# Kernel optimization log

Measured on AMD Instinct MI355X. Metric: run time of the kernel, lower is better.

## Reference

```python
"""Hybrid decoder trunk: interleaved token mixers with a shared squared-ReLU channel mixer design.

Layer i uses token mixer (i mod 2): 0 -> LongNet-style dilated sliding-window attention
(three (window, dilation) head groups merged by their softmax denominators), 1 -> MoBA-style
block-sparse attention (top-3 fully-past blocks chosen by q . mean(k) plus the causal own block).
Every layer: h += Mixer(RMSNorm(h)); h += SqReLU-MLP(RMSNorm(h)).
Both attention mixers use per-head QK RMSNorm and add a T5 relative-position bias taken from one
table shared by all layers.

Inputs: x (BATCH, SEQ, D_MODEL) float32 plus parameters (see setup_inputs).
Output: (BATCH, SEQ, D_MODEL).
"""
import math
import jax, jax.numpy as jnp
from jax import lax

D_MODEL = 1024
BATCH = 4
SEQ = 4096
DEPTH = 2

HEAD_DIM = 64
N_MIXERS = 2
DSW_GROUPS = ((128, 1), (512, 4), (2048, 16))
DSW_N_GROUPS = len(DSW_GROUPS)
DSW_HEADS_PER_GROUP = D_MODEL // (2 * HEAD_DIM)
DSW_HEADS = DSW_N_GROUPS * DSW_HEADS_PER_GROUP
DSW_OUT_WIDTH = DSW_HEADS_PER_GROUP * HEAD_DIM
MOBA_HEADS = D_MODEL // HEAD_DIM
MOBA_BLOCK = 256
MOBA_TOPK = 3
MOBA_Q_CHUNK = 32
D_FF = 4 * D_MODEL
REL_BUCKETS = 32
REL_MAX_DISTANCE = 2048
BIAS_HEADS = max(DSW_HEADS, MOBA_HEADS)

N_A_LAYERS = (DEPTH + 1) // 2
N_B_LAYERS = DEPTH // 2
EPS = 1e-6
NEG = -1e30
SCALE = HEAD_DIM ** -0.5


def rmsnorm(x, g):
    xf = x.astype(jnp.float32)
    y = xf * lax.rsqrt(jnp.mean(xf * xf, axis=-1, keepdims=True) + EPS)
    return (y * g.astype(jnp.float32)).astype(x.dtype)


def t5_bucket(dist):
    """Unidirectional T5 bucket of (query_pos - key_pos), int32 -> int32 in [0, REL_BUCKETS)."""
    n = jnp.maximum(dist, 0)
    max_exact = REL_BUCKETS // 2
    nf = jnp.maximum(n, 1).astype(jnp.float32)
    large = max_exact + (jnp.log(nf / max_exact) / math.log(REL_MAX_DISTANCE / max_exact)
                         * (REL_BUCKETS - max_exact)).astype(jnp.int32)
    large = jnp.minimum(large, REL_BUCKETS - 1)
    return jnp.where(n < max_exact, n, large)


def softmax_attend(logits, v, eq):
    """Stable softmax over last axis (float32); returns (normalised output, log-sum-exp)."""
    m = jnp.max(logits, axis=-1, keepdims=True)
    p = jnp.exp(logits - m)
    den = jnp.sum(p, axis=-1, keepdims=True)
    o = jnp.einsum(eq, p / den, v.astype(jnp.float32))
    return o, (m + jnp.log(den))[..., 0]


def dsw_group(q, k, v, rel_bias, col0, window, dilation):
    """Causal dilated sliding window: query t attends to t - dilation*i, i = 0..window/dilation.
    q, k, v: (B, H, S, hd). Returns o (B, H, S, hd) f32 and lse (B, H, S) f32."""
    B, H, S, hd = q.shape
    n = window // dilation
    blk = n
    L = S // dilation
    nb = -(-L // blk)
    Lp = nb * blk

    def to_sub(t):
        t = t.reshape(B, H, L, dilation, hd).transpose(0, 1, 3, 2, 4)
        return jnp.pad(t, ((0, 0), (0, 0), (0, 0), (0, Lp - L), (0, 0)))

    def band(t):
        t = jnp.pad(t, ((0, 0), (0, 0), (0, 0), (blk, 0), (0, 0))).reshape(B, H, dilation, nb + 1, blk, hd)
        return jnp.concatenate([t[:, :, :, :-1], t[:, :, :, 1:]], axis=4)

    qs, ks, vs = to_sub(q), to_sub(k), to_sub(v)
    qb = qs.reshape(B, H, dilation, nb, blk, hd)
    kb, vb = band(ks), band(vs)
    logits = jnp.einsum('bhrnid,bhrnjd->bhrnij', qb, kb, preferred_element_type=jnp.float32) * SCALE

    i = jnp.arange(blk)[:, None]
    j = jnp.arange(2 * blk)[None, :]
    dist = blk + i - j
    in_band = (dist >= 0) & (dist <= n)
    first = (jnp.arange(nb) == 0)[:, None, None] & (j < blk)[None]
    mask = in_band[None] & ~first
    bias = rel_bias[t5_bucket(dist * dilation)][..., col0:col0 + H].transpose(2, 0, 1)
    logits = jnp.where(mask[None, None, None], logits + bias[None, :, None, None], NEG)

    o, lse = softmax_attend(logits, vb, 'bhrnij,bhrnjd->bhrnid')
    o = o.reshape(B, H, dilation, Lp, hd)[:, :, :, :L].transpose(0, 1, 3, 2, 4).reshape(B, H, S, hd)
    lse = lse.reshape(B, H, dilation, Lp)[..., :L].transpose(0, 1, 3, 2).reshape(B, H, S)
    return o, lse


def dsw_mixer(h, w_qkv, q_gain, k_gain, w_o, rel_bias):
    B, S, _ = h.shape
    G, Hg = DSW_N_GROUPS, DSW_HEADS_PER_GROUP
    qkv = (h @ w_qkv).reshape(B, S, 3, G, Hg, HEAD_DIM)
    q = rmsnorm(qkv[:, :, 0], q_gain)
    k = rmsnorm(qkv[:, :, 1], k_gain)
    v = qkv[:, :, 2]
    outs, lses = [], []
    for g, (window, dilation) in enumerate(DSW_GROUPS):
        o, lse = dsw_group(q[:, :, g].transpose(0, 2, 1, 3), k[:, :, g].transpose(0, 2, 1, 3),
                           v[:, :, g].transpose(0, 2, 1, 3), rel_bias, g * Hg, window, dilation)
        outs.append(o)
        lses.append(lse)
    wts = jax.nn.softmax(jnp.stack(lses), axis=0)
    o = jnp.einsum('gbhs,gbhsd->bshd', wts, jnp.stack(outs)).reshape(B, S, DSW_OUT_WIDTH)
    return o.astype(h.dtype) @ w_o


def gather_blocks(blocks, idx):
    """blocks (B, H, N, blk, hd), idx (B, H, M) -> (B, H, M, blk, hd)."""
    return jax.vmap(jax.vmap(lambda bl, ix: bl[ix]))(blocks, idx)


def moba_mixer(h, w_qkv, q_gain, k_gain, w_o, rel_bias):
    B, S, _ = h.shape
    H, hd, blk = MOBA_HEADS, HEAD_DIM, MOBA_BLOCK
    qkv = (h @ w_qkv).reshape(B, S, 3, H, hd)
    q = rmsnorm(qkv[:, :, 0], q_gain).transpose(0, 2, 1, 3)
    k = rmsnorm(qkv[:, :, 1], k_gain).transpose(0, 2, 1, 3)
    v = qkv[:, :, 2].transpose(0, 2, 1, 3)
    nblk = -(-S // blk)
    Sp = nblk * blk
    pad = ((0, 0), (0, 0), (0, Sp - S), (0, 0))
    q, k, v = jnp.pad(q, pad), jnp.pad(k, pad), jnp.pad(v, pad)
    qb = q.reshape(B, H, nblk, blk, hd)
    kb = k.reshape(B, H, nblk, blk, hd)
    vb = v.reshape(B, H, nblk, blk, hd)
    pos = jnp.arange(Sp)
    qblk = pos // blk
    table_h = rel_bias[:, :H].T

    ii = jnp.arange(blk)
    own_bias = table_h[:, t5_bucket(ii[:, None] - ii[None, :])]
    lo = jnp.einsum('bhnid,bhnjd->bhnij', qb, kb, preferred_element_type=jnp.float32) * SCALE
    lo = jnp.where(ii[:, None] >= ii[None, :], lo + own_bias[None, :, None], NEG)
    o_own, lse_own = softmax_attend(lo, vb, 'bhnij,bhnjd->bhnid')
    o_own = o_own.reshape(B, H, Sp, hd)
    lse_own = lse_own.reshape(B, H, Sp)

    kmean = jnp.mean(kb.astype(jnp.float32), axis=3)
    gate = jnp.einsum('bhsd,bhnd->bhsn', q.astype(jnp.float32), kmean)
    past = jnp.arange(nblk)[None, :] < qblk[:, None]
    gate = jnp.where(past, gate, -jnp.inf)
    topk = min(MOBA_TOPK, nblk)
    _, sel = lax.top_k(gate, topk)
    sel_valid = sel < qblk[:, None]

    C = MOBA_Q_CHUNK
    nC = Sp // C

    def chunk(t):
        return jnp.moveaxis(t.reshape(B, H, nC, C, *t.shape[3:]), 2, 0)

    jj = jnp.arange(blk)
    head_ix = jnp.arange(H)[None, :, None, None]

    def attend(args):
        qc, selc, validc, posc = args
        flat = selc.reshape(B, H, C * topk)
        kg = gather_blocks(kb, flat).reshape(B, H, C, topk * blk, hd)
        vg = gather_blocks(vb, flat).reshape(B, H, C, topk * blk, hd)
        logits = jnp.einsum('bhcd,bhckd->bhck', qc, kg, preferred_element_type=jnp.float32) * SCALE
        kpos = (selc[..., None] * blk + jj).reshape(B, H, C, topk * blk)
        bias = table_h[head_ix, t5_bucket(posc[None, None, :, None] - kpos)]
        valid = jnp.repeat(validc, blk, axis=-1)
        logits = jnp.where(valid, logits + bias, NEG)
        return softmax_attend(logits, vg, 'bhck,bhckd->bhcd')

    o_sel, lse_sel = lax.map(attend, (chunk(q), chunk(sel), chunk(sel_valid), pos.reshape(nC, C)))
    o_sel = jnp.moveaxis(o_sel, 0, 2).reshape(B, H, Sp, hd)
    lse_sel = jnp.moveaxis(lse_sel, 0, 2).reshape(B, H, Sp)

    lse = jnp.logaddexp(lse_own, lse_sel)
    o = jnp.exp(lse_own - lse)[..., None] * o_own + jnp.exp(lse_sel - lse)[..., None] * o_sel
    o = o[:, :, :S].transpose(0, 2, 1, 3).reshape(B, S, H * hd)
    return o.astype(h.dtype) @ w_o


def sq_relu_mlp(h, w1, w2):
    return jnp.square(jax.nn.relu(h @ w1)) @ w2


def setup_inputs(seed: int = 0) -> dict:
    key = jax.random.key(seed)
    ks = jax.random.split(key, 16)
    D = D_MODEL
    nrm = lambda k, shape, s: jax.random.normal(k, shape, jnp.float32) * s
    a_qkv_cols = 3 * DSW_HEADS * HEAD_DIM
    b_qkv_cols = 3 * MOBA_HEADS * HEAD_DIM
    return {
        "x": nrm(ks[0], (BATCH, SEQ, D), 1.0),
        "rel_bias": nrm(ks[1], (REL_BUCKETS, BIAS_HEADS), 0.3),
        "norm_mix": 1.0 + nrm(ks[2], (DEPTH, D), 0.02),
        "norm_ffn": 1.0 + nrm(ks[3], (DEPTH, D), 0.02),
        "a_w_qkv": nrm(ks[4], (N_A_LAYERS, D, a_qkv_cols), D ** -0.5),
        "a_q_gain": 1.0 + nrm(ks[5], (N_A_LAYERS, HEAD_DIM), 0.02),
        "a_k_gain": 1.0 + nrm(ks[6], (N_A_LAYERS, HEAD_DIM), 0.02),
        "a_w_o": nrm(ks[7], (N_A_LAYERS, DSW_OUT_WIDTH, D), DSW_OUT_WIDTH ** -0.5),
        "b_w_qkv": nrm(ks[8], (N_B_LAYERS, D, b_qkv_cols), D ** -0.5),
        "b_q_gain": 1.0 + nrm(ks[9], (N_B_LAYERS, HEAD_DIM), 0.02),
        "b_k_gain": 1.0 + nrm(ks[10], (N_B_LAYERS, HEAD_DIM), 0.02),
        "b_w_o": nrm(ks[11], (N_B_LAYERS, MOBA_HEADS * HEAD_DIM, D), (MOBA_HEADS * HEAD_DIM) ** -0.5),
        "ffn_w1": nrm(ks[12], (DEPTH, D, D_FF), D ** -0.5),
        "ffn_w2": nrm(ks[13], (DEPTH, D_FF, D), 0.5 * D_FF ** -0.5),
    }


def reference(x, rel_bias, norm_mix, norm_ffn, a_w_qkv, a_q_gain, a_k_gain, a_w_o,
              b_w_qkv, b_q_gain, b_k_gain, b_w_o, ffn_w1, ffn_w2):
    h = x
    for i in range(DEPTH):
        u = rmsnorm(h, norm_mix[i])
        li = i // N_MIXERS
        if i % N_MIXERS == 0:
            h = h + dsw_mixer(u, a_w_qkv[li], a_q_gain[li], a_k_gain[li], a_w_o[li], rel_bias)
        else:
            h = h + moba_mixer(u, b_w_qkv[li], b_q_gain[li], b_k_gain[li], b_w_o[li], rel_bias)
        h = h + sq_relu_mlp(rmsnorm(h, norm_ffn[i]), ffn_w1[i], ffn_w2[i])
    return h
```

## Files before the change

### kernel.hip

```cpp
#include <hip/hip_runtime.h>
#include <cstdio>
#include <cstdint>

#define LAS __attribute__((address_space(3)))
#define GAS __attribute__((address_space(1)))
typedef unsigned short bf16_t;
typedef short bf16x8 __attribute__((ext_vector_type(8)));
typedef short s16x4 __attribute__((ext_vector_type(4)));
typedef float f32x4 __attribute__((ext_vector_type(4)));
typedef float f32x2 __attribute__((ext_vector_type(2)));
typedef float f32x16 __attribute__((ext_vector_type(16)));
typedef unsigned u32x4 __attribute__((ext_vector_type(4)));
typedef unsigned u32x2 __attribute__((ext_vector_type(2)));
typedef __bf16 bf16x2_t __attribute__((ext_vector_type(2)));

constexpr int BATCH = 4, SEQ = 4096, DM = 1024, MTOK = BATCH * SEQ, FF = 4096, HD = 64;
constexpr int NQKV0 = 4608, NO0 = 512, NQKV1 = 3072, NO1 = 1024;
constexpr float EPS = 1e-6f, LOG2E = 1.4426950408889634f, QSCALE = 0.125f * LOG2E, NEGV = -1e30f;
constexpr int TBLB_N = 4352, TBLA_N = 640, TOFF = 255;

__device__ __forceinline__ unsigned cvtpk(float lo, float hi) { f32x2 v = {lo, hi}; bf16x2_t b = __builtin_convertvector(v, bf16x2_t); return __builtin_bit_cast(unsigned, b); }
__device__ __forceinline__ float bf2f(unsigned short h) { return __builtin_bit_cast(float, (unsigned)h << 16); }
__device__ __forceinline__ float rsq(float x) { return __builtin_amdgcn_rsqf(x); }

namespace pg8 {
constexpr int BM = 256, BK = 64, HALF = 128, HTB = HALF * BK * 2, STAGE_BYTES = 8 * HTB, NXCD = 8, WGM = 4;
__host__ __device__ __forceinline__ int lds_byte(int r, int c) { const int st = (r >> 4) * 2 + (c >> 5), rr = r & 15, cc = c & 31, ob = rr * 64 + cc * 2; return st * 1024 + (ob ^ (((ob >> 9) & 1) << 5)); }
__host__ __device__ __forceinline__ void stage_rc(int b, int& R, int& C) { const int st = b / 1024, sb = b % 1024, swz = sb ^ (((sb >> 9) & 1) << 5); R = (st >> 1) * 16 + swz / 64; C = (st & 1) * 32 + (swz % 64) / 2; }
__host__ __device__ __forceinline__ int perm32(int rho) { const int n = rho >> 4, i = rho & 15; return 8 * (i >> 2) + 4 * n + (i & 3); }
struct Unit { int pm, pn; };
struct Gemm { const bf16_t* A; const bf16_t* Bt; int M, N, K; };
struct StaticOrder {
    int nM, nN, nwg, G, c;
    __host__ __device__ void init(int M, int N, int G_, int c_) { nM = M / BM; nN = N / BM; nwg = nM * nN; G = G_; c = c_; }
    __host__ __device__ bool next(int i, Unit& u) const {
        const long L = (long)i * G + c; if (L >= nwg) return false;
        int wgid = (int)L; { const int q = nwg / NXCD, r = nwg % NXCD, xcd = wgid % NXCD, off = wgid / NXCD; wgid = (xcd < r ? xcd * (q + 1) : r * (q + 1) + (xcd - r) * q) + off; }
        const int nig = WGM * nN, gid = wgid / nig, fm = gid * WGM, gsz = (nM - fm) < WGM ? (nM - fm) : WGM;
        u.pm = fm + ((wgid % nig) % gsz); u.pn = (wgid % nig) / gsz; return true;
    }
};

struct EpiQKV {
    static constexpr bool PERM = true, AFTER_DRAIN = false;
    int layer; const float* ssp; const float* gq; const float* gk; bf16_t* dst; float* kmp;
    __device__ __forceinline__ void operator()(const f32x4 (&acc)[2][2][4][2], const Unit& u, int wr, int wc, int fr, int fq) const {
        const int pn = u.pn, pm = u.pm; int kind, hh, g = 0;
        if (layer == 0) { kind = pn / 6; const int rem = pn % 6; g = rem >> 1; hh = (rem & 1) * 4 + wc; } else { kind = pn >> 2; hh = (pn & 3) * 4 + wc; }
        f32x4 gv[2][2]; const float* gp = (kind == 0) ? gq : gk;
#pragma unroll
        for (int bj = 0; bj < 2; ++bj)
#pragma unroll
            for (int n = 0; n < 2; ++n) gv[bj][n] = *(const f32x4*)(gp + 32 * bj + 8 * fq + 4 * n);
        f32x4 cs[2][2];
#pragma unroll
        for (int bj = 0; bj < 2; ++bj)
#pragma unroll
            for (int n = 0; n < 2; ++n) cs[bj][n] = (f32x4){0.f, 0.f, 0.f, 0.f};
        const bool km = (layer == 1 && kind == 1);
#pragma unroll
        for (int ai = 0; ai < 2; ++ai)
#pragma unroll
            for (int m = 0; m < 4; ++m) {
                const int row = pm * BM + ai * HALF + wr * 64 + m * 16 + fr;
                const f32x4 pv = *(const f32x4*)(ssp + (size_t)row * 4);
                const float r = rsq(((pv[0] + pv[1]) + (pv[2] + pv[3])) * (1.f / 1024.f) + EPS);
                f32x4 v[2][2];
#pragma unroll
                for (int bj = 0; bj < 2; ++bj)
#pragma unroll
                    for (int n = 0; n < 2; ++n) v[bj][n] = acc[ai][bj][m][n] * r;
                if (kind < 2) {
                    float s = 0.f;
#pragma unroll
                    for (int bj = 0; bj < 2; ++bj)
#pragma unroll
                        for (int n = 0; n < 2; ++n) { const f32x4 x = v[bj][n]; s += (x[0] * x[0] + x[1] * x[1]) + (x[2] * x[2] + x[3] * x[3]); }
                    s += __shfl_xor(s, 16); s += __shfl_xor(s, 32);
                    float rn = rsq(s * (1.f / 64.f) + EPS); if (kind == 0) rn *= QSCALE;
#pragma unroll
                    for (int bj = 0; bj < 2; ++bj)
#pragma unroll
                        for (int n = 0; n < 2; ++n) { v[bj][n] = v[bj][n] * rn * gv[bj][n]; if (km) cs[bj][n] += v[bj][n]; }
                }
                const int b = row >> 12, t = row & 4095; size_t off;
                if (layer == 0) { const int sh = 2 * g, c = t & ((1 << sh) - 1), l = t >> sh;
                    off = (size_t)(kind * 3 + g) * ((size_t)MTOK * 512) + ((((size_t)((b << sh) + c)) * 8 + hh) * (size_t)(4096 >> sh) + l) * 64; }
                else off = (size_t)kind * ((size_t)MTOK * 1024) + (((size_t)b * 16 + hh) * 4096 + t) * 64;
                bf16_t* p = dst + off + 8 * fq;
#pragma unroll
                for (int bj = 0; bj < 2; ++bj) { u32x4 w; w.x = cvtpk(v[bj][0][0], v[bj][0][1]); w.y = cvtpk(v[bj][0][2], v[bj][0][3]); w.z = cvtpk(v[bj][1][0], v[bj][1][1]); w.w = cvtpk(v[bj][1][2], v[bj][1][3]);
                    *(u32x4*)(p + 32 * bj) = w; }
            }
        if (km) {
#pragma unroll
            for (int bj = 0; bj < 2; ++bj)
#pragma unroll
                for (int n = 0; n < 2; ++n)
#pragma unroll
                    for (int e = 0; e < 4; ++e) { float x = cs[bj][n][e]; x += __shfl_xor(x, 1); x += __shfl_xor(x, 2); x += __shfl_xor(x, 4); x += __shfl_xor(x, 8); cs[bj][n][e] = x; }
            if (fr == 0) { const int b = pm >> 4, nb = pm & 15; float* kp = kmp + ((((size_t)wr * BATCH + b) * 16 + nb) * 16 + hh) * 64 + 8 * fq;
#pragma unroll
                for (int bj = 0; bj < 2; ++bj)
#pragma unroll
                    for (int n = 0; n < 2; ++n) *(f32x4*)(kp + 32 * bj + 4 * n) = cs[bj][n]; }
        }
    }
};
struct EpiUp {
    static constexpr bool PERM = true, AFTER_DRAIN = false;
    const float* ssp; bf16_t* H;
    __device__ __forceinline__ void operator()(const f32x4 (&acc)[2][2][4][2], const Unit& u, int wr, int wc, int fr, int fq) const {
#pragma unroll
        for (int ai = 0; ai < 2; ++ai)
#pragma unroll
            for (int m = 0; m < 4; ++m) {
                const int row = u.pm * BM + ai * HALF + wr * 64 + m * 16 + fr;
                const f32x4 pv = *(const f32x4*)(ssp + (size_t)row * 4);
                const float r = rsq(((pv[0] + pv[1]) + (pv[2] + pv[3])) * (1.f / 1024.f) + EPS);
                bf16_t* rowp = H + (size_t)row * FF + u.pn * BM + wc * 32 + 8 * fq;
#pragma unroll
                for (int bj = 0; bj < 2; ++bj) { f32x4 v0 = acc[ai][bj][m][0] * r, v1 = acc[ai][bj][m][1] * r;
#pragma unroll
                    for (int e = 0; e < 4; ++e) { const float a = fmaxf(v0[e], 0.f), b = fmaxf(v1[e], 0.f); v0[e] = a * a; v1[e] = b * b; }
                    u32x4 w; w.x = cvtpk(v0[0], v0[1]); w.y = cvtpk(v0[2], v0[3]); w.z = cvtpk(v1[0], v1[1]); w.w = cvtpk(v1[2], v1[3]);
                    *(u32x4*)(rowp + bj * HALF) = w; }
            }
    }
};
template <int MODE> struct EpiRes {
    static constexpr bool PERM = true, AFTER_DRAIN = true;
    const float* basef; float* out; bf16_t* hb; float* ssp;
    __device__ __forceinline__ void fused(f32x4 (&acc)[2][2][4][2], const Unit& u, int wr, int wc, int fr, int fq, LAS unsigned char* lds, int wid, int lane) const {
        LAS float* P = (LAS float*)lds;
        const int col0 = u.pn * BM + wc * 32 + 8 * fq;
#pragma unroll
        for (int ai = 0; ai < 2; ++ai)
#pragma unroll
            for (int m = 0; m < 4; ++m) {
                const int rl = ai * HALF + wr * 64 + m * 16 + fr; const size_t off = (size_t)(u.pm * BM + rl) * DM + col0; float s = 0.f;
                f32x4 bv[2][2];
#pragma unroll
                for (int bj = 0; bj < 2; ++bj) {
                    if (MODE == 0) { bv[bj][0] = *(const f32x4*)(basef + off + bj * HALF); bv[bj][1] = *(const f32x4*)(basef + off + bj * HALF + 4); }
                    else { const u32x4 w = *(const u32x4*)(hb + off + bj * HALF);
                        bv[bj][0] = (f32x4){__builtin_bit_cast(float, w.x << 16), __builtin_bit_cast(float, w.x & 0xffff0000u), __builtin_bit_cast(float, w.y << 16), __builtin_bit_cast(float, w.y & 0xffff0000u)};
                        bv[bj][1] = (f32x4){__builtin_bit_cast(float, w.z << 16), __builtin_bit_cast(float, w.z & 0xffff0000u), __builtin_bit_cast(float, w.w << 16), __builtin_bit_cast(float, w.w & 0xffff0000u)}; } }
#pragma unroll
                for (int bj = 0; bj < 2; ++bj) { const f32x4 h0 = bv[bj][0] + acc[ai][bj][m][0], h1 = bv[bj][1] + acc[ai][bj][m][1];
                    if (MODE == 2) { *(f32x4*)(out + off + bj * HALF) = h0; *(f32x4*)(out + off + bj * HALF + 4) = h1; }
                    else { u32x4 w; w.x = cvtpk(h0[0], h0[1]); w.y = cvtpk(h0[2], h0[3]); w.z = cvtpk(h1[0], h1[1]); w.w = cvtpk(h1[2], h1[3]); *(u32x4*)(hb + off + bj * HALF) = w;
                        s += ((h0[0] * h0[0] + h0[1] * h0[1]) + (h0[2] * h0[2] + h0[3] * h0[3])) + ((h1[0] * h1[0] + h1[1] * h1[1]) + (h1[2] * h1[2] + h1[3] * h1[3])); } }
                if (MODE != 2) { s += __shfl_xor(s, 16); s += __shfl_xor(s, 32); if (fq == 0) P[rl * 4 + wc] = s; }
                asm volatile("" ::: "memory");
            }
        if (MODE != 2) {
            asm volatile("s_waitcnt lgkmcnt(0)" ::: "memory"); __builtin_amdgcn_s_barrier(); asm volatile("" ::: "memory");
            const int t = wid * 64 + lane;
            if (t < 256) { const f32x4 p = *(const LAS f32x4*)(P + t * 4); ssp[(size_t)(u.pm * BM + t) * 4 + u.pn] = (p[0] + p[1]) + (p[2] + p[3]); }
        }
    }
};

template <class Epi, class Sched, bool ALIGN_EPI = false, bool SP2 = false>
__device__ __forceinline__ void gemm_phase(LAS unsigned char* lds, const Gemm g, const Sched& S, const Epi& E) {
    const int tid = threadIdx.x, wid = __builtin_amdgcn_readfirstlane(tid >> 6), lane = tid & 63, wr = wid >> 2, wc = wid & 3, fr = lane & 15, fq = lane >> 4;
    const int K = g.K, nt = K / BK;
    unsigned voffA[2], voffB[2];
#pragma unroll
    for (int i = 0; i < 2; ++i) { int R, C; stage_rc(tid * 16 + i * 8192, R, C); const int Rb = Epi::PERM ? ((R & ~31) + perm32(R & 31)) : R;
        voffA[i] = (unsigned)(R * K + C) * 2u; voffB[i] = (unsigned)(Rb * K + C) * 2u; }
    const size_t kstep = (size_t)(BK * 2);
    const size_t hstep = (size_t)HALF * K * 2;
    const size_t tstep = 2 * hstep;
    const unsigned ldsw = (unsigned)wid * 1024u;
    const int aoff = lds_byte(wr * 64 + fr, fq * 8), boff = lds_byte(wc * 32 + fr, fq * 8);
#define PG8_SA(b, h) (((b) * 2 + (h)) * HTB)
#define PG8_SB(b, h) ((4 + (b) * 2 + (h)) * HTB)
#define PG8_STAGE(bufoff, gbase, voff) do { _Pragma("unroll") for (int _i = 0; _i < 2; ++_i) \
        __builtin_amdgcn_global_load_lds((const unsigned*)((const char*)(gbase) + (voff)[_i]), (LAS unsigned*)(lds + (bufoff) + ldsw + _i * 8192), 16, 0, 0); } while (0)
#define PG8_LDA(dst, b, h) do { _Pragma("unroll") for (int m = 0; m < 4; ++m) _Pragma("unroll") for (int k = 0; k < 2; ++k) dst[m][k] = *(const LAS bf16x8*)(lds + PG8_SA(b, h) + aoff + m * 2048 + k * 1024); } while (0)
#define PG8_LDB(dst, b, h) do { _Pragma("unroll") for (int n = 0; n < 2; ++n) _Pragma("unroll") for (int k = 0; k < 2; ++k) dst[n][k] = *(const LAS bf16x8*)(lds + PG8_SB(b, h) + boff + n * 2048 + k * 1024); } while (0)
#define PG8_MMA(ai, bj, At, Bt) do { __builtin_amdgcn_s_setprio(1); _Pragma("unroll") for (int m = 0; m < 4; ++m) _Pragma("unroll") for (int n = 0; n < 2; ++n) _Pragma("unroll") for (int k = 0; k < 2; ++k) \
        acc[ai][bj][m][n] = __builtin_amdgcn_mfma_f32_16x16x32_bf16(Bt[n][k], At[m][k], acc[ai][bj][m][n], 0, 0, 0); __builtin_amdgcn_s_setprio(0); } while (0)
#define PG8_WAIT_V(n) asm volatile("s_waitcnt vmcnt(" #n ")" ::: "memory")
#define PG8_WAIT_L(n) asm volatile("s_waitcnt lgkmcnt(" #n ")" ::: "memory")
#define PG8_BAR __builtin_amdgcn_s_barrier()
#define PG8_SCHED __builtin_amdgcn_sched_barrier(0)
    Unit cur, nxt; int ui = 0;
    if (!S.next(0, cur)) return;
    f32x4 acc[2][2][4][2];
#pragma unroll
    for (int a = 0; a < 2; ++a)
#pragma unroll
        for (int b = 0; b < 2; ++b)
#pragma unroll
            for (int m = 0; m < 4; ++m)
#pragma unroll
                for (int n = 0; n < 2; ++n) acc[a][b][m][n] = (f32x4){0.f, 0.f, 0.f, 0.f};
    bf16x8 At[4][2], B0[2][2], B1[2][2];
    const char* cA = (const char*)g.A + (size_t)cur.pm * tstep; const char* cB = (const char*)g.Bt + (size_t)cur.pn * tstep;
    if constexpr (SP2) {
        PG8_STAGE(PG8_SB(0, 0), cB, voffB); PG8_STAGE(PG8_SB(0, 1), cB + hstep, voffB); PG8_STAGE(PG8_SA(0, 0), cA, voffA); PG8_STAGE(PG8_SA(0, 1), cA + hstep, voffA);
        if (wr == 1) PG8_BAR;
        PG8_WAIT_V(2); PG8_BAR;
        PG8_STAGE(PG8_SB(1, 0), cB + kstep, voffB); PG8_STAGE(PG8_SA(1, 0), cA + kstep, voffA); PG8_STAGE(PG8_SB(1, 1), cB + hstep + kstep, voffB);
        PG8_WAIT_V(6); PG8_BAR;
    } else {
        PG8_STAGE(PG8_SB(0, 0), cB, voffB); PG8_STAGE(PG8_SA(0, 0), cA, voffA); PG8_STAGE(PG8_SB(0, 1), cB + hstep, voffB); PG8_STAGE(PG8_SA(0, 1), cA + hstep, voffA);
        if (wr == 1) PG8_BAR;
        PG8_WAIT_V(4); PG8_BAR;
        PG8_STAGE(PG8_SB(1, 0), cB + kstep, voffB); PG8_STAGE(PG8_SA(1, 0), cA + kstep, voffA); PG8_STAGE(PG8_SB(1, 1), cB + hstep + kstep, voffB);
        PG8_WAIT_V(6); PG8_BAR;
    }
    for (;;) {
        const bool has_next = S.next(ui + 1, nxt);
        const char* nA = has_next ? (const char*)g.A + (size_t)nxt.pm * tstep : cA; const char* nB = has_next ? (const char*)g.Bt + (size_t)nxt.pn * tstep : cB;
        for (int t = 0; t < nt; t += 2) {
            const bool last = (t == nt - 2);
            const char* a1 = cA + (size_t)(t + 1) * kstep;
            const char* a2 = last ? nA : cA + (size_t)(t + 2) * kstep; const char* b2 = last ? nB : cB + (size_t)(t + 2) * kstep;
            const char* a3 = a2 + kstep; const char* b3 = b2 + kstep;
            if constexpr (SP2) {
            PG8_LDB(B0, 0, 0); PG8_LDB(B1, 0, 1); PG8_SCHED; PG8_LDA(At, 0, 0); PG8_STAGE(PG8_SA(1, 1), a1 + hstep, voffA);
            PG8_WAIT_V(8); PG8_WAIT_L(0); PG8_BAR; PG8_MMA(0, 0, At, B0); PG8_MMA(0, 1, At, B1); PG8_BAR; PG8_SCHED;
            PG8_LDA(At, 0, 1); PG8_STAGE(PG8_SB(0, 0), b2, voffB); PG8_STAGE(PG8_SB(0, 1), b2 + hstep, voffB); PG8_STAGE(PG8_SA(0, 0), a2, voffA);
            PG8_WAIT_V(8); PG8_WAIT_L(0); PG8_BAR; PG8_MMA(1, 0, At, B0); PG8_MMA(1, 1, At, B1); PG8_BAR; PG8_SCHED;
            PG8_LDB(B0, 1, 0); PG8_LDB(B1, 1, 1); PG8_SCHED; PG8_LDA(At, 1, 0); PG8_STAGE(PG8_SA(0, 1), a2 + hstep, voffA);
            PG8_WAIT_V(8); PG8_WAIT_L(0); PG8_BAR; PG8_MMA(0, 0, At, B0); PG8_MMA(0, 1, At, B1); PG8_BAR; PG8_SCHED;
            PG8_LDA(At, 1, 1); PG8_STAGE(PG8_SB(1, 0), b3, voffB); PG8_STAGE(PG8_SB(1, 1), b3 + hstep, voffB); PG8_STAGE(PG8_SA(1, 0), a3, voffA);
            PG8_WAIT_V(8); PG8_WAIT_L(0); PG8_BAR; PG8_MMA(1, 0, At, B0); PG8_MMA(1, 1, At, B1); PG8_BAR; PG8_SCHED;
            } else {
            PG8_LDB(B0, 0, 0); PG8_SCHED; PG8_LDA(At, 0, 0); PG8_STAGE(PG8_SA(1, 1), a1 + hstep, voffA);
            PG8_WAIT_L(8); PG8_BAR; PG8_WAIT_L(0); PG8_MMA(0, 0, At, B0); PG8_BAR; PG8_SCHED;
            PG8_LDB(B1, 0, 1); PG8_STAGE(PG8_SB(0, 0), b2, voffB);
            PG8_BAR; PG8_WAIT_L(0); PG8_MMA(0, 1, At, B1); PG8_BAR;
            PG8_LDA(At, 0, 1); PG8_STAGE(PG8_SA(0, 0), a2, voffA);
            PG8_BAR; PG8_WAIT_L(0); PG8_MMA(1, 0, At, B0); PG8_BAR; PG8_SCHED;
            PG8_STAGE(PG8_SB(0, 1), b2 + hstep, voffB);
            PG8_WAIT_V(6); PG8_BAR; PG8_MMA(1, 1, At, B1); PG8_BAR;
            PG8_LDB(B0, 1, 0); PG8_SCHED; PG8_LDA(At, 1, 0); PG8_STAGE(PG8_SA(0, 1), a2 + hstep, voffA);
            PG8_WAIT_L(8); PG8_BAR; PG8_WAIT_L(0); PG8_MMA(0, 0, At, B0); PG8_BAR; PG8_SCHED;
            PG8_LDB(B1, 1, 1); PG8_STAGE(PG8_SB(1, 0), b3, voffB);
            PG8_BAR; PG8_WAIT_L(0); PG8_MMA(0, 1, At, B1); PG8_BAR;
            PG8_LDA(At, 1, 1); PG8_STAGE(PG8_SA(1, 0), a3, voffA);
            PG8_BAR; PG8_WAIT_L(0); PG8_MMA(1, 0, At, B0); PG8_BAR; PG8_SCHED;
            PG8_STAGE(PG8_SB(1, 1), b3 + hstep, voffB);
            PG8_WAIT_V(6); PG8_BAR; PG8_MMA(1, 1, At, B1); PG8_BAR;
            }
        }
        if constexpr (ALIGN_EPI) { if (wr == 0) PG8_BAR; }
        if constexpr (!Epi::AFTER_DRAIN) { E(acc, cur, wr, wc, fr, fq); }
        if (!has_next) break;
#pragma unroll
        for (int a = 0; a < 2; ++a)
#pragma unroll
            for (int b = 0; b < 2; ++b)
#pragma unroll
                for (int m = 0; m < 4; ++m)
#pragma unroll
                    for (int n = 0; n < 2; ++n) acc[a][b][m][n] = (f32x4){0.f, 0.f, 0.f, 0.f};
        cur = nxt; cA = nA; cB = nB; ++ui;
        if constexpr (ALIGN_EPI) { if (wr == 1) PG8_BAR; }
    }
    PG8_WAIT_V(0);
    if constexpr (!ALIGN_EPI) { if (wr == 0) PG8_BAR; }
    PG8_BAR;
    if constexpr (Epi::AFTER_DRAIN) { E.fused(acc, cur, wr, wc, fr, fq, lds, wid, lane); }
#undef PG8_SA
#undef PG8_SB
#undef PG8_STAGE
#undef PG8_LDA
#undef PG8_LDB
#undef PG8_MMA
#undef PG8_WAIT_V
#undef PG8_WAIT_L
#undef PG8_BAR
#undef PG8_SCHED
}
}

namespace att {
constexpr int KB_OFF = 0, VB_OFF = 32768, TBL_OFF = 65536, OST_OFF = 68608, WS_OFF = OST_OFF + 8 * 4096, LDS_END = WS_OFF + 8 * 128;
__device__ __forceinline__ int crow(int r, int hi) { return (r & 3) + 8 * (r >> 2) + 4 * hi; }
#define ATT_WAIT_BAR() asm volatile("s_waitcnt vmcnt(0) lgkmcnt(0)\n\ts_barrier" ::: "memory")
__device__ __forceinline__ void glds16(const void* gsrc, unsigned lds_dst) { unsigned keep;
    asm volatile("s_mov_b32 %0, m0\n\ts_mov_b32 m0, %2\n\ts_nop 0\n\tglobal_load_lds_dwordx4 %1, off\n\ts_mov_b32 m0, %0" : "=&s"(keep) : "v"(gsrc), "s"(lds_dst) : "memory"); }

struct StreamDesc {
    const bf16_t* Q; const bf16_t* K; const bf16_t* V;
    int i0, R;
    const float* tblg;
    bf16_t* O; int o_row0, o_rstride;
    float* L;
};
constexpr int S_KB = 0, S_VB = 49152, S_TBL = 98304, S_OST = 101376, S_WS = S_OST + 8 * 4096, S_END = S_WS + 8 * 128;
__device__ __forceinline__ void stream(LAS unsigned char* lds, const StreamDesc& U) {
    const int tid = threadIdx.x, lane = tid & 63, r32 = lane & 31, hi = lane >> 5; const int wid = __builtin_amdgcn_readfirstlane(tid >> 6);
    LAS float* tbl = (LAS float*)(lds + S_TBL);
    { int t_ = tid; asm volatile("" : "+v"(t_));
      for (int i = t_; i < TBLA_N / 4; i += 512) ((LAS f32x4*)tbl)[i] = ((const f32x4*)U.tblg)[i]; }
    const unsigned lds0 = (unsigned)(uintptr_t)lds;
#define ATT_DMA(t) do { int l_ = lane; asm volatile("" : "+v"(l_)); const int sl_ = (t) % 6; \
        glds16(U.K + (size_t)l_ * 64 + wid * 8 + (size_t)(t) * 4096, (unsigned)__builtin_amdgcn_readfirstlane((int)(lds0 + S_KB + sl_ * 8192 + wid * 1024))); \
        glds16(U.V + (size_t)(16 * (wid & 3) + (l_ >> 2)) * 64 + (wid >> 2) * 32 + (l_ & 3) * 8 + (size_t)(t) * 4096, (unsigned)__builtin_amdgcn_readfirstlane((int)(lds0 + S_VB + sl_ * 8192 + wid * 1024))); } while (0)
    const int t_first = (U.i0 >> 1) - 2 > 0 ? (U.i0 >> 1) - 2 : 0, t_last = (U.i0 >> 1) + 4 * U.R - 1;
    int r = 0;
    int qt = U.i0 + wid;
    bf16x8 qr[4], qn[4];
#pragma unroll
    for (int d0 = 0; d0 < 4; ++d0) { qr[d0] = *(const bf16x8*)(U.Q + (size_t)(qt * 32 + r32) * 64 + d0 * 16 + hi * 8);
        qn[d0] = *(const bf16x8*)(U.Q + (size_t)((U.R > 1 ? qt + 8 : qt) * 32 + r32) * 64 + d0 * 16 + hi * 8); }
    ATT_DMA(t_first); ATT_DMA(t_first + 1);
    f32x16 o[2], ol; o[0] = (f32x16){0.f, 0.f, 0.f, 0.f, 0.f, 0.f, 0.f, 0.f, 0.f, 0.f, 0.f, 0.f, 0.f, 0.f, 0.f, 0.f}; o[1] = o[0]; ol = o[0];
    const int vb0 = (int)(unsigned)(uintptr_t)(lds + S_VB) + ((lane >> 4) & 1) * 32 + (lane & 3) * 8 + (4 * hi + ((lane & 15) >> 2)) * 64;
    const bf16x8 ones = {0x3F80, 0x3F80, 0x3F80, 0x3F80, 0x3F80, 0x3F80, 0x3F80, 0x3F80};
    LAS bf16_t* stg = (LAS bf16_t*)(lds + S_OST) + wid * 2048;
    LAS float* wsl = (LAS float*)(lds + S_WS) + wid * 32;
    ATT_WAIT_BAR();
#define ST_TILEH(tt, H0, H1) do { const int kbase_ = (tt) * 64, qrow_ = qt * 32 + r32, sl_ = (tt) % 6; \
        const LAS float* tp_ = tbl + (383 - (qrow_ - kbase_) + 4 * hi); f32x16 p0, p1; \
        _Pragma("unroll") for (int rr = 0; rr < 16; ++rr) { const int cc = (rr & 3) + 8 * (rr >> 2); if (H0) p0[rr] = tp_[cc]; if (H1) p1[rr] = tp_[cc + 32]; } \
        const LAS unsigned char* kb_ = lds + S_KB + sl_ * 8192 + hi * 1024 + r32 * 16; \
        _Pragma("unroll") for (int d0 = 0; d0 < 4; ++d0) { \
            if (H0) { const bf16x8 kf0_ = *(const LAS bf16x8*)(kb_ + d0 * 2048); p0 = __builtin_amdgcn_mfma_f32_32x32x16_bf16(kf0_, qr[d0], p0, 0, 0, 0); } \
            if (H1) { const bf16x8 kf1_ = *(const LAS bf16x8*)(kb_ + d0 * 2048 + 512); p1 = __builtin_amdgcn_mfma_f32_32x32x16_bf16(kf1_, qr[d0], p1, 0, 0, 0); } } \
        _Pragma("unroll") for (int rr = 0; rr < 16; ++rr) { if (H0) p0[rr] = __builtin_amdgcn_exp2f(p0[rr]); if (H1) p1[rr] = __builtin_amdgcn_exp2f(p1[rr]); } \
        u32x4 pw[4]; \
        _Pragma("unroll") for (int k = 0; k < 2; ++k) { \
            if (H0) pw[k] = (u32x4){cvtpk(p0[8 * k], p0[8 * k + 1]), cvtpk(p0[8 * k + 2], p0[8 * k + 3]), cvtpk(p0[8 * k + 4], p0[8 * k + 5]), cvtpk(p0[8 * k + 6], p0[8 * k + 7])}; \
            if (H1) pw[2 + k] = (u32x4){cvtpk(p1[8 * k], p1[8 * k + 1]), cvtpk(p1[8 * k + 2], p1[8 * k + 3]), cvtpk(p1[8 * k + 4], p1[8 * k + 5]), cvtpk(p1[8 * k + 6], p1[8 * k + 7])}; } \
        _Pragma("unroll") for (int ks = (H0) ? 0 : 2; ks < ((H1) ? 4 : 2); ++ks) ol = __builtin_amdgcn_mfma_f32_32x32x16_bf16(__builtin_bit_cast(bf16x8, pw[ks]), ones, ol, 0, 0, 0); \
        const int vb_ = vb0 + sl_ * 8192; \
        _Pragma("unroll") for (int d0 = 0; d0 < 2; ++d0) { s16x4 vlo[4], vhi[4]; \
            _Pragma("unroll") for (int ks = (H0) ? 0 : 2; ks < ((H1) ? 4 : 2); ++ks) { vlo[ks] = __builtin_bit_cast(s16x4, __builtin_amdgcn_ds_read_tr16_b64_v4i16((LAS s16x4*)(uintptr_t)(unsigned)(vb_ + d0 * 4096 + ks * 1024))); \
                                                             vhi[ks] = __builtin_bit_cast(s16x4, __builtin_amdgcn_ds_read_tr16_b64_v4i16((LAS s16x4*)(uintptr_t)(unsigned)(vb_ + d0 * 4096 + ks * 1024 + 512))); } \
            _Pragma("unroll") for (int ks = (H0) ? 0 : 2; ks < ((H1) ? 4 : 2); ++ks) { const bf16x8 vf = (bf16x8){vlo[ks][0], vlo[ks][1], vlo[ks][2], vlo[ks][3], vhi[ks][0], vhi[ks][1], vhi[ks][2], vhi[ks][3]}; \
                o[d0] = __builtin_amdgcn_mfma_f32_32x32x16_bf16(__builtin_bit_cast(bf16x8, pw[ks]), vf, o[d0], 0, 0, 0); } } } while (0)
#define ST_TILE(tt) ST_TILEH(tt, true, true)
    int pend_qt = -1;
#define ST_FLUSH() do { if (pend_qt >= 0) { \
        { const float lv = wsl[r32]; float* lp = U.L + (size_t)(U.o_row0 + (pend_qt * 32 + r32) * U.o_rstride) * 8; if (hi == 0) *lp = lv; } \
        _Pragma("unroll") for (int i = 0; i < 4; ++i) { const int row = i * 8 + (lane >> 3), ch = lane & 7; const u32x4 v = *(const LAS u32x4*)(stg + row * 64 + ch * 8); \
            *(u32x4*)(U.O + (size_t)(U.o_row0 + (pend_qt * 32 + row) * U.o_rstride) * 512 + ch * 8) = v; } \
        if (r + 1 < U.R) { _Pragma("unroll") for (int d0 = 0; d0 < 4; ++d0) qn[d0] = *(const bf16x8*)(U.Q + (size_t)((qt + 8) * 32 + r32) * 64 + d0 * 16 + hi * 8); } \
        pend_qt = -1; } } while (0)
    for (int t = t_first; t < t_last; t += 2) {
        if (t + 2 < t_last) { ATT_DMA(t + 2); ATT_DMA(t + 3); }
        ST_FLUSH();
        if (r < U.R) {
            const int wend = qt >> 1;
            const bool a0 = (t >= wend - 2) && (t <= wend), a1 = (t + 1 >= wend - 2) && (t + 1 <= wend);
            const bool odd = qt & 1;
            if (a0 && a1) {
                if (t == wend - 2) { if (odd) { ST_TILEH(t, false, true); ST_TILE(t + 1); } else { ST_TILE(t); ST_TILE(t + 1); } }
                else { if (!odd) { ST_TILE(t); ST_TILEH(t + 1, true, false); } else { ST_TILE(t); ST_TILE(t + 1); } } }
            else if (a0) { if (!odd && t == wend) ST_TILEH(t, true, false); else ST_TILE(t); }
            else if (a1) { if (odd && t + 1 == wend - 2) ST_TILEH(t + 1, false, true); else ST_TILE(t + 1); }
            if (wend == t || wend == t + 1) {
#pragma unroll
                for (int rr = 0; rr < 16; ++rr) { const int orow = crow(rr, hi);
#pragma unroll
                    for (int d0 = 0; d0 < 2; ++d0) stg[orow * 64 + d0 * 32 + r32] = (bf16_t)(cvtpk(o[d0][rr], 0.f) & 0xffffu);
                    if (r32 == 0) wsl[orow] = ol[rr]; }
                pend_qt = qt; ++r; qt += 8;
                o[0] = (f32x16){0.f, 0.f, 0.f, 0.f, 0.f, 0.f, 0.f, 0.f, 0.f, 0.f, 0.f, 0.f, 0.f, 0.f, 0.f, 0.f}; o[1] = o[0]; ol = o[0];
#pragma unroll
                for (int d0 = 0; d0 < 4; ++d0) qr[d0] = qn[d0];
            }
        }
        ATT_WAIT_BAR();
    }
    ST_FLUSH();
    asm volatile("s_waitcnt vmcnt(0)" ::: "memory");
#undef ST_FLUSH
#undef ATT_DMA
#undef ST_TILE
#undef ST_TILEH
}

constexpr int D_KB = 0, D_VB = 32768, D_TBL = 65536, D_KM = 82944, D_OST = 91136, D_END = D_OST + 8 * 4096;
__device__ __forceinline__ void moba_pair(LAS unsigned char* lds, int p, const bf16_t* Qs, const bf16_t* Ks, const bf16_t* Vs, const float* tblg, const float* kmp0, const float* kmp1, bf16_t* O) {
    const int tid = threadIdx.x, lane = tid & 63, r32 = lane & 31, hi = lane >> 5; const int wid = __builtin_amdgcn_readfirstlane(tid >> 6);
    LAS float* tbl = (LAS float*)(lds + D_TBL);
    const int qbA = 2 * p, qbB = 2 * p + 1, NT = 8 * p + 8, NTA = 8 * p + 4;
    const unsigned lds0 = (unsigned)(uintptr_t)lds;
#define MD_DMA(t) do { int l_ = lane; asm volatile("" : "+v"(l_)); \
        glds16(Ks + (size_t)l_ * 64 + wid * 8 + (size_t)(t) * 4096, (unsigned)__builtin_amdgcn_readfirstlane((int)(lds0 + D_KB + ((t) & 3) * 8192 + wid * 1024))); \
        glds16(Vs + (size_t)(16 * (wid & 3) + (l_ >> 2)) * 64 + (wid >> 2) * 32 + (l_ & 3) * 8 + (size_t)(t) * 4096, (unsigned)__builtin_amdgcn_readfirstlane((int)(lds0 + D_VB + ((t) & 3) * 8192 + wid * 1024))); } while (0)
    for (int i = tid; i < TBLB_N / 4; i += 512) ((LAS f32x4*)tbl)[i] = ((const f32x4*)tblg)[i];
    {   LAS bf16_t* kmh = (LAS bf16_t*)(lds + D_KM); LAS bf16_t* kml = kmh + 32 * 64;
        for (int i = tid; i < 32 * 64; i += 512) { const int j = i >> 6, d = i & 63; float x = 0.f;
            if (j < qbB) x = (kmp0[(size_t)j * 1024 + d] + kmp1[(size_t)j * 1024 + d]) * (1.f / 256.f);
            const unsigned hb = cvtpk(x, 0.f) & 0xffffu; const float xl = x - bf2f((unsigned short)hb);
            kmh[i] = (bf16_t)hb; kml[i] = (bf16_t)(cvtpk(xl, 0.f) & 0xffffu); } }
    const int qt = (wid < 4) ? wid : 11 - wid;
    const int qrowA = qbA * 256 + qt * 32 + r32, qrowB = qrowA + 256;
    bf16x8 qrA[4], qrB[4];
#pragma unroll
    for (int d0 = 0; d0 < 4; ++d0) { qrA[d0] = *(const bf16x8*)(Qs + (size_t)qrowA * 64 + d0 * 16 + hi * 8); qrB[d0] = *(const bf16x8*)(Qs + (size_t)qrowB * 64 + d0 * 16 + hi * 8); }
    MD_DMA(0); MD_DMA(1);
    ATT_WAIT_BAR();
    MD_DMA(2);
    unsigned selA = 0u, selB = 0u;
#define MD_GATE(SEL, QR, QB) do { f32x16 g0 = {0.f, 0.f, 0.f, 0.f, 0.f, 0.f, 0.f, 0.f, 0.f, 0.f, 0.f, 0.f, 0.f, 0.f, 0.f, 0.f}; \
        const LAS unsigned char* kb_ = lds + D_KM + r32 * 128 + hi * 16; \
        _Pragma("unroll") for (int d0 = 0; d0 < 4; ++d0) { const bf16x8 ah = *(const LAS bf16x8*)(kb_ + d0 * 32), al = *(const LAS bf16x8*)(kb_ + 4096 + d0 * 32); \
            g0 = __builtin_amdgcn_mfma_f32_32x32x16_bf16(ah, QR[d0], g0, 0, 0, 0); g0 = __builtin_amdgcn_mfma_f32_32x32x16_bf16(al, QR[d0], g0, 0, 0, 0); } \
        float gt[16]; \
        _Pragma("unroll") for (int r = 0; r < 8; ++r) { const float mine = g0[r], oth = __shfl_xor(mine, 32); const int jm = (r & 3) + 8 * (r >> 2); gt[jm] = hi ? oth : mine; gt[jm + 4] = hi ? mine : oth; } \
        _Pragma("unroll") for (int rep = 0; rep < 3; ++rep) { float best = -__builtin_inff(); int bi = -1; \
            _Pragma("unroll") for (int j = 0; j < 16; ++j) { const bool ok = (j < (QB)) && !((SEL >> j) & 1u) && (gt[j] > best); if (ok) { best = gt[j]; bi = j; } } \
            if (bi >= 0) SEL |= 1u << bi; } \
        SEL |= 1u << (QB); } while (0)
    MD_GATE(selA, qrA, qbA);
    MD_GATE(selB, qrB, qbB);
    LAS unsigned char* qal = lds + D_OST + wid * 4096 + lane * 16;
#pragma unroll
    for (int d0 = 0; d0 < 4; ++d0) *(LAS bf16x8*)(qal + d0 * 1024) = qrA[d0];
#define QA(d0) (*(const LAS bf16x8*)(qal + (d0) * 1024))
#define QB_(d0) qrB[d0]
    const int vb0 = (int)(unsigned)(uintptr_t)(lds + D_VB) + ((lane >> 4) & 1) * 32 + (lane & 3) * 8 + (4 * hi + ((lane & 15) >> 2)) * 64;
    f32x16 oA[2], oB[2]; float olA = 0.f, olB = 0.f; oA[0] = (f32x16){0.f, 0.f, 0.f, 0.f, 0.f, 0.f, 0.f, 0.f, 0.f, 0.f, 0.f, 0.f, 0.f, 0.f, 0.f, 0.f}; oA[1] = oA[0]; oB[0] = oA[0]; oB[1] = oA[0];
#define MD_QK(P0, P1, SEL, QROW, QR, t) do { const int kb_ = 64 * (t); const bool sel_ = (SEL >> ((t) >> 2)) & 1u; \
        const int base_ = sel_ ? (4095 - (QROW - kb_) + 4 * hi) : (4096 + 4 * hi); const LAS float* tp_ = tbl + base_; \
        _Pragma("unroll") for (int r = 0; r < 16; ++r) { const int cc = (r & 3) + 8 * (r >> 2); P0[r] = tp_[cc]; P1[r] = tp_[cc + 32]; } \
        const LAS unsigned char* kq_ = lds + D_KB + ((t) & 3) * 8192 + hi * 1024 + r32 * 16; \
        _Pragma("unroll") for (int d0 = 0; d0 < 4; ++d0) { const bf16x8 kf0_ = *(const LAS bf16x8*)(kq_ + d0 * 2048), kf1_ = *(const LAS bf16x8*)(kq_ + d0 * 2048 + 512); \
            const bf16x8 qf_ = QR(d0); P0 = __builtin_amdgcn_mfma_f32_32x32x16_bf16(kf0_, qf_, P0, 0, 0, 0); P1 = __builtin_amdgcn_mfma_f32_32x32x16_bf16(kf1_, qf_, P1, 0, 0, 0); } } while (0)
#define MD_EXP(PW, P0, P1, OL) do { float s_ = 0.f; \
        _Pragma("unroll") for (int r = 0; r < 16; ++r) { P0[r] = __builtin_amdgcn_exp2f(P0[r]); P1[r] = __builtin_amdgcn_exp2f(P1[r]); s_ += P0[r] + P1[r]; } OL += s_; \
        _Pragma("unroll") for (int k = 0; k < 2; ++k) { PW[k] = (u32x4){cvtpk(P0[8 * k], P0[8 * k + 1]), cvtpk(P0[8 * k + 2], P0[8 * k + 3]), cvtpk(P0[8 * k + 4], P0[8 * k + 5]), cvtpk(P0[8 * k + 6], P0[8 * k + 7])}; \
            PW[2 + k] = (u32x4){cvtpk(P1[8 * k], P1[8 * k + 1]), cvtpk(P1[8 * k + 2], P1[8 * k + 3]), cvtpk(P1[8 * k + 4], P1[8 * k + 5]), cvtpk(P1[8 * k + 6], P1[8 * k + 7])}; } } while (0)
#define MD_PV(OO, PW, t) do { const int vb_ = vb0 + ((t) & 3) * 8192; \
        _Pragma("unroll") for (int d0 = 0; d0 < 2; ++d0) { s16x4 vlo[4], vhi[4]; \
            _Pragma("unroll") for (int ks = 0; ks < 4; ++ks) { vlo[ks] = __builtin_bit_cast(s16x4, __builtin_amdgcn_ds_read_tr16_b64_v4i16((LAS s16x4*)(uintptr_t)(unsigned)(vb_ + d0 * 4096 + ks * 1024))); \
                                                             vhi[ks] = __builtin_bit_cast(s16x4, __builtin_amdgcn_ds_read_tr16_b64_v4i16((LAS s16x4*)(uintptr_t)(unsigned)(vb_ + d0 * 4096 + ks * 1024 + 512))); } \
            _Pragma("unroll") for (int ks = 0; ks < 4; ++ks) { const bf16x8 vf = (bf16x8){vlo[ks][0], vlo[ks][1], vlo[ks][2], vlo[ks][3], vhi[ks][0], vhi[ks][1], vhi[ks][2], vhi[ks][3]}; \
                OO[d0] = __builtin_amdgcn_mfma_f32_32x32x16_bf16(__builtin_bit_cast(bf16x8, PW[ks]), vf, OO[d0], 0, 0, 0); } } } while (0)
#define MD_SB() __builtin_amdgcn_sched_barrier(0)
    for (int t = 0; t < NT; ++t) {
        const bool dma = (t + 3 < NT);
        if (dma) MD_DMA(t + 3);
        const bool needA = (t < NTA) && (t - 8 * p <= (qt >> 1)), needB = (t < NTA) || (t - NTA <= (qt >> 1));
        if (needA) {
            f32x16 a0, a1, b0, b1; u32x4 pwa[4], pwb[4];
            { const int kb_ = 64 * t; const bool sa_ = (selA >> (t >> 2)) & 1u, sb_ = (selB >> (t >> 2)) & 1u;
              const LAS float* ta_ = tbl + (sa_ ? (4095 - (qrowA - kb_) + 4 * hi) : (4096 + 4 * hi)); const LAS float* tb_ = tbl + (sb_ ? (4095 - (qrowB - kb_) + 4 * hi) : (4096 + 4 * hi));
#pragma unroll
              for (int r = 0; r < 16; ++r) { const int cc = (r & 3) + 8 * (r >> 2); a0[r] = ta_[cc]; a1[r] = ta_[cc + 32]; b0[r] = tb_[cc]; b1[r] = tb_[cc + 32]; }
              const LAS unsigned char* kq_ = lds + D_KB + (t & 3) * 8192 + hi * 1024 + r32 * 16;
#pragma unroll
              for (int d0 = 0; d0 < 4; ++d0) { const bf16x8 kf0_ = *(const LAS bf16x8*)(kq_ + d0 * 2048), kf1_ = *(const LAS bf16x8*)(kq_ + d0 * 2048 + 512); const bf16x8 qa_ = QA(d0), qb_ = qrB[d0];
                  a0 = __builtin_amdgcn_mfma_f32_32x32x16_bf16(kf0_, qa_, a0, 0, 0, 0); a1 = __builtin_amdgcn_mfma_f32_32x32x16_bf16(kf1_, qa_, a1, 0, 0, 0);
                  b0 = __builtin_amdgcn_mfma_f32_32x32x16_bf16(kf0_, qb_, b0, 0, 0, 0); b1 = __builtin_amdgcn_mfma_f32_32x32x16_bf16(kf1_, qb_, b1, 0, 0, 0); } }
            MD_EXP(pwa, a0, a1, olA); MD_EXP(pwb, b0, b1, olB);
            { const int vb_ = vb0 + (t & 3) * 8192;
#pragma unroll
              for (int d0 = 0; d0 < 2; ++d0) { s16x4 vlo[4], vhi[4];
#pragma unroll
                  for (int ks = 0; ks < 4; ++ks) { vlo[ks] = __builtin_bit_cast(s16x4, __builtin_amdgcn_ds_read_tr16_b64_v4i16((LAS s16x4*)(uintptr_t)(unsigned)(vb_ + d0 * 4096 + ks * 1024)));
                                                   vhi[ks] = __builtin_bit_cast(s16x4, __builtin_amdgcn_ds_read_tr16_b64_v4i16((LAS s16x4*)(uintptr_t)(unsigned)(vb_ + d0 * 4096 + ks * 1024 + 512))); }
#pragma unroll
                  for (int ks = 0; ks < 4; ++ks) { const bf16x8 vf = (bf16x8){vlo[ks][0], vlo[ks][1], vlo[ks][2], vlo[ks][3], vhi[ks][0], vhi[ks][1], vhi[ks][2], vhi[ks][3]};
                      oA[d0] = __builtin_amdgcn_mfma_f32_32x32x16_bf16(__builtin_bit_cast(bf16x8, pwa[ks]), vf, oA[d0], 0, 0, 0);
                      oB[d0] = __builtin_amdgcn_mfma_f32_32x32x16_bf16(__builtin_bit_cast(bf16x8, pwb[ks]), vf, oB[d0], 0, 0, 0); } } }
        } else if (needB) {
            f32x16 b0, b1; u32x4 pwb[4];
            MD_QK(b0, b1, selB, qrowB, QB_, t); MD_EXP(pwb, b0, b1, olB); MD_PV(oB, pwb, t);
        }
        if (t + 3 < NT) asm volatile("s_waitcnt vmcnt(4) lgkmcnt(0)\n\ts_barrier" ::: "memory");
        else if (t + 2 < NT) asm volatile("s_waitcnt vmcnt(2) lgkmcnt(0)\n\ts_barrier" ::: "memory");
        else ATT_WAIT_BAR();
    }
    LAS bf16_t* stg = (LAS bf16_t*)(lds + D_OST) + wid * 2048;
    LAS float* wsf = (LAS float*)(lds + D_KM) + wid * 64;
#define MD_OUT(OO, OL, QB) do { { float l_ = OL + __shfl_xor(OL, 32); if (hi == 0) wsf[r32] = __builtin_amdgcn_rcpf(l_); } asm volatile("s_waitcnt lgkmcnt(0)" ::: "memory"); \
        _Pragma("unroll") for (int r = 0; r < 16; ++r) { const int orow = crow(r, hi); const float sc = wsf[orow]; \
            _Pragma("unroll") for (int d0 = 0; d0 < 2; ++d0) stg[orow * 64 + d0 * 32 + r32] = (bf16_t)(cvtpk(OO[d0][r] * sc, 0.f) & 0xffffu); } \
        asm volatile("s_waitcnt lgkmcnt(0)" ::: "memory"); \
        _Pragma("unroll") for (int i = 0; i < 4; ++i) { const int row = i * 8 + (lane >> 3), ch = lane & 7; const u32x4 v = *(const LAS u32x4*)(stg + row * 64 + ch * 8); \
            *(u32x4*)(O + (size_t)((QB) * 256 + qt * 32 + row) * 1024 + ch * 8) = v; } \
        asm volatile("s_waitcnt lgkmcnt(0)" ::: "memory"); } while (0)
    MD_OUT(oA, olA, qbA);
    MD_OUT(oB, olB, qbB);
    ATT_WAIT_BAR();
#undef MD_DMA
#undef MD_GATE
#undef MD_QK
#undef MD_EXP
#undef MD_PV
#undef MD_SB
#undef QA
#undef QB_
#undef MD_OUT
}
}

constexpr int NWAVES = 8;
#ifndef MK_N_LAUNCHES
#define MK_N_LAUNCHES 1
#endif
constexpr int N_LAUNCHES = MK_N_LAUNCHES, PER_PHASE = 12;
constexpr size_t MiB = 1u << 20;
constexpr size_t WS_CTL = 0, CTL_ZERO_BYTES = 32 * 1024;
constexpr size_t WS_SS = 1 * MiB;
constexpr size_t WS_KM = WS_SS + 512 * 1024;
constexpr size_t WS_TBLB = 2 * MiB;
constexpr size_t WS_TBLA = WS_TBLB + 512 * 1024;
constexpr size_t WS_LA = 3 * MiB;
constexpr size_t WS_W = 6 * MiB;
constexpr size_t W_QKV0 = WS_W, W_O0 = W_QKV0 + 9 * MiB, W_QKV1 = W_O0 + 1 * MiB, W_O1 = W_QKV1 + 6 * MiB, W_UP0 = W_O1 + 2 * MiB, W_UP1 = W_UP0 + 8 * MiB, W_DN0 = W_UP1 + 8 * MiB, W_DN1 = W_DN0 + 8 * MiB;
constexpr size_t WS_HB = 56 * MiB;
constexpr size_t WS_OG = 56 * MiB;
constexpr size_t WS_QKV = 104 * MiB;
constexpr size_t WS_O0 = 104 * MiB;
constexpr size_t WS_O1 = 200 * MiB;
constexpr size_t WS_H = 104 * MiB;
constexpr size_t WS_END = 256 * MiB;
static_assert(W_DN1 + 8 * MiB == WS_HB && WS_H + 128 * MiB <= WS_END && WS_QKV + 144 * MiB <= WS_END, "d_ws map");
constexpr int CW_BAR = 4096;
constexpr int RING_BYTES = 131072, LDS_BYTES = 163840, LDSCTL_OFF = LDS_BYTES - 512, MISC_OFF = LDSCTL_OFF + 320;
static_assert(att::S_END <= LDSCTL_OFF && att::D_END <= RING_BYTES, "attention LDS");

typedef GAS unsigned gu32;
#define RLX_AGENT __ATOMIC_RELAXED, __HIP_MEMORY_SCOPE_AGENT
#define XB_TMO      128
#define XB_XCNT(j)  (256  + 64 * (j))
#define XB_XSUB(j)  (1280 + 64 * (j))
#define XB_XGEN(j)  (2304 + 64 * (j))
#define XB_TOP      3328
#define XB_TOPGEN   3392
#define XCD_BAR_WORDS 3456
#define XB_SPIN_CAP (1u << 18)
__device__ __forceinline__ unsigned xb_ld(unsigned* p)              { return __hip_atomic_load(p, __ATOMIC_RELAXED, __HIP_MEMORY_SCOPE_AGENT); }
__device__ __forceinline__ unsigned xb_add(unsigned* p, unsigned v) { return __hip_atomic_fetch_add(p, v, __ATOMIC_RELAXED, __HIP_MEMORY_SCOPE_AGENT); }
__device__ __forceinline__ unsigned xb_xcc_id() { return (unsigned)__builtin_amdgcn_s_getreg((3 << 11) | 20) & 0xFu; }
#define XB_SPIN(cond, bar) do { unsigned _sp = 0; while (cond) { __builtin_amdgcn_s_sleep(1); \
    if ((++_sp & 255u) == 0u) { if (xb_ld(&(bar)[XB_TMO])) break; if (_sp > XB_SPIN_CAP) { atomicAdd(&(bar)[XB_TMO], 1u); break; } } } } while (0)
struct XcdBarrier { unsigned* bar; unsigned x; volatile LAS unsigned* st; };
__device__ __forceinline__ XcdBarrier xcd_barrier_post(unsigned* bar, volatile LAS unsigned* st) {
    XcdBarrier b; b.bar = bar; b.x = xb_xcc_id(); b.st = st;
    if (threadIdx.x == 0) (void)xb_add(&bar[XB_XCNT(b.x)], 1u);
    return b;
}
__device__ __forceinline__ void xcd_barrier_complete(unsigned* bar, unsigned x, unsigned& nloc, unsigned& nx) {
    const unsigned G = gridDim.x * gridDim.y * gridDim.z;
    unsigned sum, cnt, mine, sp = 0u;
    for (;;) {
        sum = 0u; cnt = 0u; mine = 0u;
#pragma unroll
        for (unsigned j = 0; j < 16; ++j) { const unsigned c = xb_ld(&bar[XB_XCNT(j)]); sum += c; cnt += (c > 0u) ? 1u : 0u; mine = (j == x) ? c : mine; }
        if (sum == G) break;
        __builtin_amdgcn_s_sleep(1);
        if ((++sp & 255u) == 0u) { if (xb_ld(&bar[XB_TMO])) break; if (sp > XB_SPIN_CAP) { atomicAdd(&bar[XB_TMO], 1u); break; } }
    }
    nloc = mine > 0u ? mine : 1u; nx = cnt > 0u ? cnt : 1u;
}
__device__ __forceinline__ void xcd_barrier(const XcdBarrier& b) {
    asm volatile("s_waitcnt vmcnt(0)" ::: "memory");
    __syncthreads();
    if (threadIdx.x == 0) {
        unsigned* bar = b.bar;
        __builtin_amdgcn_s_waitcnt(0);
        unsigned nloc = b.st[0], nx = b.st[1];
        if (nloc == 0u) { xcd_barrier_complete(bar, b.x, nloc, nx); b.st[0] = nloc; b.st[1] = nx; }
        const unsigned old = xb_add(&bar[XB_XSUB(b.x)], 1u);
        const unsigned gen = old / nloc;
        if (old + 1u == (gen + 1u) * nloc) {
            __builtin_amdgcn_fence(__ATOMIC_RELEASE, "agent");
            asm volatile("s_waitcnt vmcnt(0)" ::: "memory");
            const unsigned og = xb_add(&bar[XB_TOP], 1u);
            const unsigned tg = og / nx;
            if (og + 1u == (tg + 1u) * nx) xb_add(&bar[XB_TOPGEN], 1u);
            else XB_SPIN(xb_ld(&bar[XB_TOPGEN]) == tg, bar);
            __builtin_amdgcn_fence(__ATOMIC_ACQUIRE, "agent");
            xb_add(&bar[XB_XGEN(b.x)], 1u);
            asm volatile("s_waitcnt vmcnt(0)" ::: "memory");
        } else {
            XB_SPIN(xb_ld(&bar[XB_XGEN(b.x)]) == gen, bar);
            __builtin_amdgcn_fence(__ATOMIC_ACQUIRE, "agent");
            asm volatile("s_waitcnt vmcnt(0)" ::: "memory");
        }
    }
    __syncthreads();
}

__device__ __forceinline__ float wave_sum(float v) {
#pragma unroll
    for (int o = 1; o < 64; o <<= 1) v += __shfl_xor(v, o);
    return v;
}
__device__ __forceinline__ float wave_max(float v) {
#pragma unroll
    for (int o = 1; o < 64; o <<= 1) v = fmaxf(v, __shfl_xor(v, o));
    return v;
}
__device__ __forceinline__ void p0_transpose_item(const float* W, int K, int N, bf16_t* WT, const float* gain, bool perm, LAS float* scr, int item, int lane) {
    const int nblk = N / 32, kb = item / nblk, nb = item % nblk, k0 = 64 * kb, n0 = 32 * nb;
    const int kr = lane >> 3, c4 = (lane & 7) * 4;
    f32x4 v[8]; float gs[8];
#pragma unroll
    for (int i = 0; i < 8; ++i) { v[i] = *(const f32x4*)(W + (size_t)(k0 + 8 * i + kr) * N + n0 + c4); gs[i] = gain ? gain[k0 + 8 * i + kr] : 1.f; }
#pragma unroll
    for (int i = 0; i < 8; ++i) { LAS float* s = scr + (8 * i + kr) * 33 + c4; s[0] = v[i][0] * gs[i]; s[1] = v[i][1] * gs[i]; s[2] = v[i][2] * gs[i]; s[3] = v[i][3] * gs[i]; }
    asm volatile("s_waitcnt lgkmcnt(0)" ::: "memory");
    const int c = lane & 7;
    const int orow0 = perm ? ((n0 & ~255) + ((n0 >> 5) & 1) * 128 + ((n0 >> 6) & 3) * 32) : n0;
#pragma unroll
    for (int j = 0; j < 4; ++j) { const int n = (lane >> 3) + 8 * j; const LAS float* s = scr + (8 * c) * 33 + n;
        u32x4 o; o.x = cvtpk(s[0 * 33], s[1 * 33]); o.y = cvtpk(s[2 * 33], s[3 * 33]); o.z = cvtpk(s[4 * 33], s[5 * 33]); o.w = cvtpk(s[6 * 33], s[7 * 33]);
        *(u32x4*)(WT + (size_t)(orow0 + n) * K + k0 + 8 * c) = o; }
    asm volatile("s_waitcnt lgkmcnt(0)" ::: "memory");
}
__device__ __forceinline__ int t5_bucket(int n) {
    if (n < 16) return n;
    const int thr[15] = {22, 30, 40, 54, 73, 99, 134, 182, 246, 332, 450, 609, 825, 1117, 1513};
    int b = 16;
#pragma unroll
    for (int k = 0; k < 15; ++k) b += (n >= thr[k]) ? 1 : 0;
    return b;
}

struct Args { const float* in[14]; float* out; unsigned char* ws; int ph_lo, ph_hi, li, pad; };

__global__ void __launch_bounds__(NWAVES * 64, 2) hybrid_fwd(Args args) {
    extern __shared__ __attribute__((aligned(16))) unsigned char lds_raw[];
    LAS unsigned char* lds = (LAS unsigned char*)lds_raw;
    volatile LAS unsigned* MISC = (volatile LAS unsigned*)(lds + MISC_OFF);
    const int tid = threadIdx.x, lane = tid & 63, wave = __builtin_amdgcn_readfirstlane(tid >> 6);
    const int G = gridDim.x, bx = blockIdx.x, vcu = (G % 8 == 0) ? (bx % 8) * (G / 8) + bx / 8 : bx;
    unsigned char* ws = args.ws;
    unsigned* ctl = (unsigned*)(ws + WS_CTL);
    const float* x = args.in[0]; const float* rel_bias = args.in[1]; const float* norm_mix = args.in[2]; const float* norm_ffn = args.in[3];
    const float* a_w_qkv = args.in[4]; const float* a_q_gain = args.in[5]; const float* a_k_gain = args.in[6]; const float* a_w_o = args.in[7];
    const float* b_w_qkv = args.in[8]; const float* b_q_gain = args.in[9]; const float* b_k_gain = args.in[10]; const float* b_w_o = args.in[11];
    const float* ffn_w1 = args.in[12]; const float* ffn_w2 = args.in[13];
    float* out = args.out;
    float* ssp = (float*)(ws + WS_SS); float* kmp = (float*)(ws + WS_KM); float* tblB = (float*)(ws + WS_TBLB); float* tblA = (float*)(ws + WS_TBLA); float* la = (float*)(ws + WS_LA);
    bf16_t* HB = (bf16_t*)(ws + WS_HB); bf16_t* OG = (bf16_t*)(ws + WS_OG); bf16_t* QKV = (bf16_t*)(ws + WS_QKV); bf16_t* O0 = (bf16_t*)(ws + WS_O0); bf16_t* O1 = (bf16_t*)(ws + WS_O1); bf16_t* HH = (bf16_t*)(ws + WS_H);

    for (int u = tid; u < (LDS_BYTES - LDSCTL_OFF) / 4; u += NWAVES * 64) ((LAS unsigned*)(lds + LDSCTL_OFF))[u] = 0u;
    __syncthreads();
    XcdBarrier bar; bar.bar = ctl + CW_BAR; bar.x = 0; bar.st = nullptr;
    if (N_LAUNCHES != PER_PHASE) bar = xcd_barrier_post(ctl + CW_BAR, MISC + 8);
#define GRID_BAR() do { if (N_LAUNCHES != PER_PHASE) xcd_barrier(bar); } while (0)
    const int lo = args.ph_lo, hi = args.ph_hi;
#define IN(k) (lo <= (k) && (k) < hi)
#define BOTH(k) (IN(k) && IN((k) + 1))

    constexpr int I0 = (DM / 64) * (NQKV0 / 32), I1 = (NO0 / 64) * (DM / 32), I2 = (DM / 64) * (NQKV1 / 32), I3 = (NO1 / 64) * (DM / 32), I4 = (DM / 64) * (FF / 32), I5 = (FF / 64) * (DM / 32);
    constexpr int NITEMS_A = I0 + I1, NITEMS = NITEMS_A + I4 + I5 + I2 + I3 + I4 + I5;
#define P0_ITEM(it_) do { int r = (it_); LAS float* scr_ = (LAS float*)(lds + wave * 16384); \
        if (r < I0) { p0_transpose_item(a_w_qkv, DM, NQKV0, (bf16_t*)(ws + W_QKV0), norm_mix, true, scr_, r, lane); break; } r -= I0; \
        if (r < I1) { p0_transpose_item(a_w_o, NO0, DM, (bf16_t*)(ws + W_O0), nullptr, false, scr_, r, lane); break; } r -= I1; \
        if (r < I4) { p0_transpose_item(ffn_w1, DM, FF, (bf16_t*)(ws + W_UP0), norm_ffn, false, scr_, r, lane); break; } r -= I4; \
        if (r < I5) { p0_transpose_item(ffn_w2, FF, DM, (bf16_t*)(ws + W_DN0), nullptr, false, scr_, r, lane); break; } r -= I5; \
        if (r < I2) { p0_transpose_item(b_w_qkv, DM, NQKV1, (bf16_t*)(ws + W_QKV1), norm_mix + DM, true, scr_, r, lane); break; } r -= I2; \
        if (r < I3) { p0_transpose_item(b_w_o, NO1, DM, (bf16_t*)(ws + W_O1), nullptr, false, scr_, r, lane); break; } r -= I3; \
        if (r < I4) { p0_transpose_item(ffn_w1 + (size_t)DM * FF, DM, FF, (bf16_t*)(ws + W_UP1), norm_ffn + DM, false, scr_, r, lane); break; } r -= I4; \
        p0_transpose_item(ffn_w2 + (size_t)FF * DM, FF, DM, (bf16_t*)(ws + W_DN1), nullptr, false, scr_, r, lane); } while (0)
    if (IN(0)) {
        const int gw = vcu * NWAVES + wave, NGW = G * NWAVES;
        for (int it = gw; it < NITEMS_A; it += NGW) P0_ITEM(it);
        for (int m = 2 * gw; m < MTOK; m += 2 * NGW) {
            f32x4 v[2][4]; float s[2] = {0.f, 0.f};
#pragma unroll
            for (int q = 0; q < 2; ++q)
#pragma unroll
                for (int j = 0; j < 2; ++j) { const f32x4* xp = (const f32x4*)(x + (size_t)(m + q) * DM + 512 * j + 8 * lane); v[q][2 * j] = xp[0]; v[q][2 * j + 1] = xp[1]; }
#pragma unroll
            for (int q = 0; q < 2; ++q) {
#pragma unroll
                for (int j = 0; j < 4; ++j) s[q] += (v[q][j][0] * v[q][j][0] + v[q][j][1] * v[q][j][1]) + (v[q][j][2] * v[q][j][2] + v[q][j][3] * v[q][j][3]);
                s[q] = wave_sum(s[q]);
#pragma unroll
                for (int j = 0; j < 2; ++j) { u32x4 w; w.x = cvtpk(v[q][2 * j][0], v[q][2 * j][1]); w.y = cvtpk(v[q][2 * j][2], v[q][2 * j][3]); w.z = cvtpk(v[q][2 * j + 1][0], v[q][2 * j + 1][1]); w.w = cvtpk(v[q][2 * j + 1][2], v[q][2 * j + 1][3]);
                    *(u32x4*)(HB + (size_t)(m + q) * DM + 512 * j + 8 * lane) = w; }
                if (lane == 0) *(f32x4*)(ssp + (size_t)(m + q) * 4) = (f32x4){s[q], 0.f, 0.f, 0.f};
            }
        }
        {
            float mb = 0.f;
            for (int i = lane; i < 32 * 24; i += 64) mb = fmaxf(mb, rel_bias[i]);
            mb = wave_max(mb);
            const float refA = (8.f * wave_max(fabsf(a_q_gain[lane])) * wave_max(fabsf(a_k_gain[lane])) + mb) * LOG2E;
            const float refB = (8.f * wave_max(fabsf(b_q_gain[lane])) * wave_max(fabsf(b_k_gain[lane])) + mb) * LOG2E;
            const int gt = vcu * 512 + tid, NGT = G * 512;
            for (int e = gt; e < 16 * TBLB_N; e += NGT) { const int h = e / TBLB_N, idx = e % TBLB_N, dist = 4095 - idx;
                tblB[e] = (dist < 0) ? NEGV : rel_bias[t5_bucket(dist) * 24 + h] * LOG2E - refB; }
            for (int e = gt; e < 24 * TBLA_N; e += NGT) { const int col = e / TBLA_N, idx = e % TBLA_N, dist = 383 - idx, g = col >> 3;
                tblA[e] = (dist < 0 || dist > 128) ? NEGV : rel_bias[t5_bucket(dist << (2 * g)) * 24 + col] * LOG2E - refA; }
        }
        if (BOTH(0)) GRID_BAR();
    }
    if (IN(1)) {
        pg8::Gemm g{HB, (const bf16_t*)(ws + W_QKV0), MTOK, NQKV0, DM}; pg8::StaticOrder S; S.init(MTOK, NQKV0, G, bx);
        pg8::EpiQKV E{0, ssp, a_q_gain, a_k_gain, QKV, nullptr};
        pg8::gemm_phase<pg8::EpiQKV, pg8::StaticOrder, true, true>(lds, g, S, E);
        {
            const int nun = (MTOK / 256) * (NQKV0 / 256), full = nun % G, nidle = full ? G - full : G;
            if (bx >= full || full == 0) { const int iw = ((full ? bx - full : bx) * NWAVES + wave), NIW = nidle * NWAVES;
                for (int it = NITEMS_A + iw; it < NITEMS; it += NIW) P0_ITEM(it); }
        }
        if (BOTH(1)) GRID_BAR();
    }
    if (IN(2)) {
        const int nit = 768, perw = (nit + G - 1) / G;
        for (int k = 0; k < 3; ++k) {
            int item;
            if (G == 256) item = (k == 0) ? vcu : 256 + 2 * vcu + (k - 1);
            else { item = vcu * perw + k; if (k >= perw || item >= nit) break; }
            int g, sq, i0, R;
            if (item < 128) { g = 0; sq = item >> 2; i0 = (item & 3) * 32; R = 4; }
            else if (item < 256) { g = 1; sq = item - 128; i0 = 0; R = 4; }
            else { g = 2; sq = item - 256; i0 = 0; R = 1; }
            const int sh = 2 * g, dil = 1 << sh, Lg = SEQ >> sh, hh = sq & 7, vb = sq >> 3, b = vb >> sh, c = vb & (dil - 1);
            att::StreamDesc U;
            const size_t seqoff = (size_t)sq * Lg * 64;
            U.Q = QKV + (size_t)(0 * 3 + g) * ((size_t)MTOK * 512) + seqoff; U.K = QKV + (size_t)(1 * 3 + g) * ((size_t)MTOK * 512) + seqoff; U.V = QKV + (size_t)(2 * 3 + g) * ((size_t)MTOK * 512) + seqoff;
            U.i0 = i0; U.R = R; U.tblg = tblA + (size_t)(g * 8 + hh) * TBLA_N;
            U.O = OG + (size_t)g * ((size_t)MTOK * 512) + hh * 64; U.o_row0 = b * SEQ + c; U.o_rstride = dil;
            U.L = la + (size_t)g * ((size_t)MTOK * 8) + hh;
            att::stream(lds, U);
        }
        if (BOTH(2)) GRID_BAR();
    }
    if (IN(3)) {
        const int gt = vcu * 512 + tid, NGT = G * 512;
        for (int e = gt; e < MTOK * 64; e += NGT) {
            const int row = e >> 6, c8 = e & 63, hh = c8 >> 3;
            float acc8[8] = {0.f, 0.f, 0.f, 0.f, 0.f, 0.f, 0.f, 0.f}; float l = 0.f;
#pragma unroll
            for (int g = 0; g < 3; ++g) { const u32x4 w = *(const u32x4*)(OG + (size_t)g * ((size_t)MTOK * 512) + (size_t)row * 512 + c8 * 8);
                l += la[(size_t)g * ((size_t)MTOK * 8) + (size_t)row * 8 + hh];
#pragma unroll
                for (int k = 0; k < 4; ++k) { acc8[2 * k] += __builtin_bit_cast(float, w[k] << 16); acc8[2 * k + 1] += __builtin_bit_cast(float, w[k] & 0xffff0000u); } }
            const float rl = 1.f / l; u32x4 o;
            o.x = cvtpk(acc8[0] * rl, acc8[1] * rl); o.y = cvtpk(acc8[2] * rl, acc8[3] * rl); o.z = cvtpk(acc8[4] * rl, acc8[5] * rl); o.w = cvtpk(acc8[6] * rl, acc8[7] * rl);
            *(u32x4*)(O0 + (size_t)row * 512 + c8 * 8) = o;
        }
        if (BOTH(3)) GRID_BAR();
    }
    if (IN(4)) {
        pg8::Gemm g{O0, (const bf16_t*)(ws + W_O0), MTOK, DM, NO0}; pg8::StaticOrder S; S.init(MTOK, DM, G, bx);
        pg8::EpiRes<0> E{x, out, HB, ssp};
        pg8::gemm_phase<pg8::EpiRes<0>, pg8::StaticOrder, false, true>(lds, g, S, E);
        if (BOTH(4)) GRID_BAR();
    }
#define UP_PHASE(PU, WUP) \
    if (IN(PU)) { pg8::Gemm g{HB, (const bf16_t*)(ws + (WUP)), MTOK, FF, DM}; pg8::StaticOrder S; S.init(MTOK, FF, G, bx); pg8::EpiUp E{ssp, HH}; \
        pg8::gemm_phase<pg8::EpiUp, pg8::StaticOrder, true, true>(lds, g, S, E); if (BOTH(PU)) GRID_BAR(); }
#define DN_PHASE(PD, WDN, MODE) \
    if (IN(PD)) { pg8::Gemm g{HH, (const bf16_t*)(ws + (WDN)), MTOK, DM, FF}; pg8::StaticOrder S; S.init(MTOK, DM, G, bx); pg8::EpiRes<MODE> E{nullptr, out, HB, ssp}; \
        pg8::gemm_phase<pg8::EpiRes<MODE>, pg8::StaticOrder, false, true>(lds, g, S, E); if (BOTH(PD)) GRID_BAR(); }
    UP_PHASE(5, W_UP0)
    DN_PHASE(6, W_DN0, 1)
    if (IN(7)) {
        pg8::Gemm g{HB, (const bf16_t*)(ws + W_QKV1), MTOK, NQKV1, DM}; pg8::StaticOrder S; S.init(MTOK, NQKV1, G, bx);
        pg8::EpiQKV E{1, ssp, b_q_gain, b_k_gain, QKV, kmp};
        pg8::gemm_phase<pg8::EpiQKV, pg8::StaticOrder, true, true>(lds, g, S, E);
        if (BOTH(7)) GRID_BAR();
    }
    if (IN(8)) {
        const int per = (512 + G - 1) / G;
        for (int i = 0; i < per; ++i) {
            int bh, p;
            if (per == 2) { const int s = vcu & 3; bh = vcu >> 2; p = (i == 0) ? s : 7 - s; }
            else { const int uid = vcu * per + i; if (uid >= 512) break; bh = uid >> 3; p = uid & 7; }
            const int b = bh >> 4, h = bh & 15;
            const size_t seqoff = (size_t)bh * SEQ * 64;
            att::moba_pair(lds, p, QKV + seqoff, QKV + (size_t)MTOK * 1024 + seqoff, QKV + (size_t)2 * MTOK * 1024 + seqoff, tblB + (size_t)h * TBLB_N,
                           kmp + (((size_t)0 * BATCH + b) * 16 * 16 + h) * 64, kmp + (((size_t)1 * BATCH + b) * 16 * 16 + h) * 64, O1 + (size_t)(b * SEQ) * 1024 + h * 64);
        }
        if (BOTH(8)) GRID_BAR();
    }
    if (IN(9)) {
        pg8::Gemm g{O1, (const bf16_t*)(ws + W_O1), MTOK, DM, NO1}; pg8::StaticOrder S; S.init(MTOK, DM, G, bx);
        pg8::EpiRes<1> E{nullptr, out, HB, ssp};
        pg8::gemm_phase<pg8::EpiRes<1>, pg8::StaticOrder, false, true>(lds, g, S, E);
        if (BOTH(9)) GRID_BAR();
    }
    UP_PHASE(10, W_UP1)
    DN_PHASE(11, W_DN1, 2)
#undef IN
#undef BOTH
}

extern "C" void kernel_launch(void* const* d_in, const int* in_sizes, int n_in, void* d_out, int out_size, void* d_ws, size_t ws_size, hipStream_t stream) {
    static int grid = 0;
    if (grid == 0) {
        if (n_in != 14 || in_sizes[0] != MTOK * DM || out_size != MTOK * DM || ws_size < WS_END) { fprintf(stderr, "kernel_launch: unexpected shapes (n_in %d, in0 %d, out %d, ws %zu); nothing launched\n", n_in, n_in > 0 ? in_sizes[0] : -1, out_size, ws_size); grid = -1; return; }
        int dev = 0, cus = 0, per_cu = 0;
        if (hipGetDevice(&dev) != hipSuccess || hipDeviceGetAttribute(&cus, hipDeviceAttributeMultiprocessorCount, dev) != hipSuccess) { fprintf(stderr, "kernel_launch: device query failed\n"); grid = -1; return; }
        if (hipFuncSetAttribute((const void*)hybrid_fwd, hipFuncAttributeMaxDynamicSharedMemorySize, LDS_BYTES) != hipSuccess) { fprintf(stderr, "kernel_launch: hipFuncSetAttribute failed\n"); grid = -1; return; }
        if (hipOccupancyMaxActiveBlocksPerMultiprocessor(&per_cu, (const void*)hybrid_fwd, NWAVES * 64, LDS_BYTES) != hipSuccess || per_cu < 1) fprintf(stderr, "kernel_launch: note: occupancy query reports %d workgroups per CU\n", per_cu);
        (void)hipGetLastError();
        grid = cus;
        if (grid != 256) { fprintf(stderr, "kernel_launch: built for a 256-CU device, found %d CUs; nothing launched\n", cus); grid = -1; return; }
    }
    if (grid < 0) return;
    if (hipMemsetAsync((char*)d_ws + WS_CTL, 0, CTL_ZERO_BYTES, stream) != hipSuccess) { fprintf(stderr, "kernel_launch: hipMemsetAsync failed\n"); return; }
    Args a{};
    for (int i = 0; i < 14; ++i) a.in[i] = (const float*)d_in[i];
    a.out = (float*)d_out; a.ws = (unsigned char*)d_ws;
    if (N_LAUNCHES == 1) { a.ph_lo = 0; a.ph_hi = PER_PHASE; a.li = 0; hipLaunchKernelGGL(hybrid_fwd, dim3(grid), dim3(NWAVES * 64), LDS_BYTES, stream, a); }
    else for (int li = 0; li < PER_PHASE; ++li) { a.ph_lo = li; a.ph_hi = li + 1; a.li = li; hipLaunchKernelGGL(hybrid_fwd, dim3(grid), dim3(NWAVES * 64), LDS_BYTES, stream, a); }
    const hipError_t le = hipPeekAtLastError();
    if (le != hipSuccess) fprintf(stderr, "kernel_launch: launch failed: %s\n", hipGetErrorName(le));
}
```

Baseline: 1.046 ms.

## Use FP8 for layer-0 QKV GEMM, K/V storage and attention QK products

Quantizes normalized activations and QKV weights to FP8 and runs most of the layer-0 QKV projection with scaled FP8 MFMA. Only the first token panel of each sequence keeps a bf16 path. K is stored as FP8 and both attention kernels compute QK with FP8 MFMA, while MoBA V is emitted transposed in FP8 from a fused QKV/V^T GEMM schedule. The goal is to halve memory traffic and raise matrix throughput, at the cost of precision and more complex scheduling.

```diff
diff --git a/kernel.hip b/kernel.hip
--- a/kernel.hip
+++ b/kernel.hip
@@ -12,6 +12,8 @@
 typedef float f32x16 __attribute__((ext_vector_type(16)));
 typedef unsigned u32x4 __attribute__((ext_vector_type(4)));
 typedef unsigned u32x2 __attribute__((ext_vector_type(2)));
+typedef int i32x8 __attribute__((ext_vector_type(8)));
+typedef int i32x4_ __attribute__((ext_vector_type(4)));
 typedef __bf16 bf16x2_t __attribute__((ext_vector_type(2)));
 
 constexpr int BATCH = 4, SEQ = 4096, DM = 1024, MTOK = BATCH * SEQ, FF = 4096, HD = 64;
@@ -23,6 +25,8 @@
 __device__ __forceinline__ float bf2f(unsigned short h) { return __builtin_bit_cast(float, (unsigned)h << 16); }
 __device__ __forceinline__ float rsq(float x) { return __builtin_amdgcn_rsqf(x); }
 
+__device__ __forceinline__ unsigned pk4_bf8(float a, float b, float c, float d) { int w = __builtin_amdgcn_cvt_pk_bf8_f32(a, b, 0, false); return (unsigned)__builtin_amdgcn_cvt_pk_bf8_f32(c, d, w, true); }
+__device__ __forceinline__ unsigned pk4_fp8(float a, float b, float c, float d) { int w = __builtin_amdgcn_cvt_pk_fp8_f32(a, b, 0, false); return (unsigned)__builtin_amdgcn_cvt_pk_fp8_f32(c, d, w, true); }
 namespace pg8 {
 constexpr int BM = 256, BK = 64, HALF = 128, HTB = HALF * BK * 2, STAGE_BYTES = 8 * HTB, NXCD = 8, WGM = 4;
 __host__ __device__ __forceinline__ int lds_byte(int r, int c) { const int st = (r >> 4) * 2 + (c >> 5), rr = r & 15, cc = c & 31, ob = rr * 64 + cc * 2; return st * 1024 + (ob ^ (((ob >> 9) & 1) << 5)); }
@@ -43,9 +47,9 @@
 
 struct EpiQKV {
     static constexpr bool PERM = true, AFTER_DRAIN = false;
-    int layer; const float* ssp; const float* gq; const float* gk; bf16_t* dst; float* kmp;
+    int layer; const float* ssp; const float* gq; const float* gk; bf16_t* dst; float* kmp; int pn_off;
     __device__ __forceinline__ void operator()(const f32x4 (&acc)[2][2][4][2], const Unit& u, int wr, int wc, int fr, int fq) const {
-        const int pn = u.pn, pm = u.pm; int kind, hh, g = 0;
+        const int pn = u.pn + pn_off, pm = u.pm; int kind, hh, g = 0;
         if (layer == 0) { kind = pn / 6; const int rem = pn % 6; g = rem >> 1; hh = (rem & 1) * 4 + wc; } else { kind = pn >> 2; hh = (pn & 3) * 4 + wc; }
         f32x4 gv[2][2]; const float* gp = (kind == 0) ? gq : gk;
 #pragma unroll
@@ -87,10 +91,20 @@
                 if (layer == 0) { const int sh = 2 * g, c = t & ((1 << sh) - 1), l = t >> sh;
                     off = (size_t)(kind * 3 + g) * ((size_t)MTOK * 512) + ((((size_t)((b << sh) + c)) * 8 + hh) * (size_t)(4096 >> sh) + l) * 64; }
                 else off = (size_t)kind * ((size_t)MTOK * 1024) + (((size_t)b * 16 + hh) * 4096 + t) * 64;
+                if (kind == 1) {
+                    unsigned char* p8;
+                    if (layer == 0) { const int sh = 2 * g, c = t & ((1 << sh) - 1), l = t >> sh;
+                        p8 = (unsigned char*)(dst + (size_t)(3 + g) * ((size_t)MTOK * 512)) + ((((size_t)((b << sh) + c)) * 8 + hh) * (size_t)(4096 >> sh) + l) * 64 + 8 * fq; }
+                    else p8 = (unsigned char*)(dst + (size_t)MTOK * 1024) + (((size_t)b * 16 + hh) * 4096 + t) * 64 + 8 * fq;
+#pragma unroll
+                    for (int bj = 0; bj < 2; ++bj) { u32x2 w8; w8.x = pk4_fp8(v[bj][0][0], v[bj][0][1], v[bj][0][2], v[bj][0][3]); w8.y = pk4_fp8(v[bj][1][0], v[bj][1][1], v[bj][1][2], v[bj][1][3]);
+                        *(u32x2*)(p8 + 32 * bj) = w8; }
+                } else {
                 bf16_t* p = dst + off + 8 * fq;
 #pragma unroll
                 for (int bj = 0; bj < 2; ++bj) { u32x4 w; w.x = cvtpk(v[bj][0][0], v[bj][0][1]); w.y = cvtpk(v[bj][0][2], v[bj][0][3]); w.z = cvtpk(v[bj][1][0], v[bj][1][1]); w.w = cvtpk(v[bj][1][2], v[bj][1][3]);
                     *(u32x4*)(p + 32 * bj) = w; }
+                }
             }
         if (km) {
 #pragma unroll
@@ -105,6 +119,57 @@
 #pragma unroll
                     for (int n = 0; n < 2; ++n) *(f32x4*)(kp + 32 * bj + 4 * n) = cs[bj][n]; }
         }
+    }
+};
+struct EpiVT {
+    static constexpr bool PERM = true, AFTER_DRAIN = false;
+    const float* ssp; unsigned char* v8t;
+    __device__ __forceinline__ void operator()(const f32x4 (&acc)[2][2][4][2], const Unit& u, int wr, int wc, int fr, int fq) const {
+        float rt[2][8];
+#pragma unroll
+        for (int bj = 0; bj < 2; ++bj)
+#pragma unroll
+            for (int i = 0; i < 8; ++i) { const f32x4 pv = *(const f32x4*)(ssp + (size_t)(u.pn * BM + bj * HALF + wc * 32 + 8 * fq + i) * 4); rt[bj][i] = rsq(((pv[0] + pv[1]) + (pv[2] + pv[3])) * (1.f / 1024.f) + EPS); }
+#pragma unroll
+        for (int ai = 0; ai < 2; ++ai)
+#pragma unroll
+            for (int m = 0; m < 4; ++m) {
+                const int rowg = u.pm * BM + ai * HALF + wr * 64 + m * 16 + fr, hh = rowg >> 6, d = rowg & 63;
+#pragma unroll
+                for (int bj = 0; bj < 2; ++bj) { const int tok = u.pn * BM + bj * HALF + wc * 32 + 8 * fq, b = tok >> 12, t = tok & 4095;
+                    const f32x4 x0 = acc[ai][bj][m][0], x1 = acc[ai][bj][m][1]; u32x2 w8;
+                    w8.x = pk4_fp8(x0[0] * rt[bj][0], x0[1] * rt[bj][1], x0[2] * rt[bj][2], x0[3] * rt[bj][3]); w8.y = pk4_fp8(x1[0] * rt[bj][4], x1[1] * rt[bj][5], x1[2] * rt[bj][6], x1[3] * rt[bj][7]);
+                    *(u32x2*)(v8t + ((((size_t)b * 16 + hh) * 64 + (t >> 6)) * 64 + d) * 64 + (t & 63)) = w8; }
+            }
+    }
+};
+struct EpiQKVT {
+    static constexpr bool PERM = true, AFTER_DRAIN = false;
+    EpiQKV q; EpiVT v; int pm0, pn0;
+    __device__ __forceinline__ void operator()(const f32x4 (&acc)[2][2][4][2], const Unit& u, int wr, int wc, int fr, int fq) const {
+        if (u.pn >= pn0) { const Unit w{u.pm - pm0, u.pn - pn0}; v(acc, w, wr, wc, fr, fq); } else q(acc, u, wr, wc, fr, fq);
+    }
+};
+struct QKVTOrder {
+    StaticOrder s0, s1; int first1, pm0, pn0;
+    __host__ __device__ void init(int M, int G, int c, int pm0_, int pn0_) { s0.init(M, 2048, G, c); s1.init(1024, M, G, c); first1 = s0.nwg / G; pm0 = pm0_; pn0 = pn0_; }
+    __host__ __device__ bool next(int i, Unit& u) const {
+        if (i < first1) return s0.next(i, u);
+        if (!s1.next(i - first1, u)) return false;
+        u.pm += pm0; u.pn += pn0; return true;
+    }
+};
+struct SkipFirstPanelOrder {
+    StaticOrder s;
+    __host__ __device__ void init(int G, int c) { s.init(60 * 256, 4608, G, c); }
+    __host__ __device__ bool next(int i, Unit& u) const { if (!s.next(i, u)) return false; u.pm += u.pm / 15 + 1; return true; }
+};
+struct FirstPanelOrder {
+    int G, c;
+    __host__ __device__ void init(int G_, int c_) { G = G_; c = c_; }
+    __host__ __device__ bool next(int i, Unit& u) const {
+        const int e = i * G + (G - 1 - c); if (e >= 72) return false;
+        u.pm = 16 * (e / 18); u.pn = e % 18; return true;
     }
 };
 struct EpiUp {
@@ -162,7 +227,7 @@
     }
 };
 
-template <class Epi, class Sched, bool ALIGN_EPI = false, bool SP2 = false>
+template <class Epi, class Sched, bool ALIGN_EPI = false, bool SP2 = false, bool FP8 = false>
 __device__ __forceinline__ void gemm_phase(LAS unsigned char* lds, const Gemm g, const Sched& S, const Epi& E) {
     const int tid = threadIdx.x, wid = __builtin_amdgcn_readfirstlane(tid >> 6), lane = tid & 63, wr = wid >> 2, wc = wid & 3, fr = lane & 15, fq = lane >> 4;
     const int K = g.K, nt = K / BK;
@@ -179,10 +244,17 @@
 #define PG8_SB(b, h) ((4 + (b) * 2 + (h)) * HTB)
 #define PG8_STAGE(bufoff, gbase, voff) do { _Pragma("unroll") for (int _i = 0; _i < 2; ++_i) \
         __builtin_amdgcn_global_load_lds((const unsigned*)((const char*)(gbase) + (voff)[_i]), (LAS unsigned*)(lds + (bufoff) + ldsw + _i * 8192), 16, 0, 0); } while (0)
-#define PG8_LDA(dst, b, h) do { _Pragma("unroll") for (int m = 0; m < 4; ++m) _Pragma("unroll") for (int k = 0; k < 2; ++k) dst[m][k] = *(const LAS bf16x8*)(lds + PG8_SA(b, h) + aoff + m * 2048 + k * 1024); } while (0)
-#define PG8_LDB(dst, b, h) do { _Pragma("unroll") for (int n = 0; n < 2; ++n) _Pragma("unroll") for (int k = 0; k < 2; ++k) dst[n][k] = *(const LAS bf16x8*)(lds + PG8_SB(b, h) + boff + n * 2048 + k * 1024); } while (0)
-#define PG8_MMA(ai, bj, At, Bt) do { __builtin_amdgcn_s_setprio(1); _Pragma("unroll") for (int m = 0; m < 4; ++m) _Pragma("unroll") for (int n = 0; n < 2; ++n) _Pragma("unroll") for (int k = 0; k < 2; ++k) \
-        acc[ai][bj][m][n] = __builtin_amdgcn_mfma_f32_16x16x32_bf16(Bt[n][k], At[m][k], acc[ai][bj][m][n], 0, 0, 0); __builtin_amdgcn_s_setprio(0); } while (0)
+#define PG8_LD8(d8, p_) do { const u32x4 l_ = *(const LAS u32x4*)(p_), h_ = *(const LAS u32x4*)((p_) + 1024); \
+        d8[0] = (int)l_.x; d8[1] = (int)l_.y; d8[2] = (int)l_.z; d8[3] = (int)l_.w; d8[4] = (int)h_.x; d8[5] = (int)h_.y; d8[6] = (int)h_.z; d8[7] = (int)h_.w; } while (0)
+#define PG8_LDA(dst, b, h) do { _Pragma("unroll") for (int m = 0; m < 4; ++m) PG8_LD8(dst[m], lds + PG8_SA(b, h) + aoff + m * 2048); } while (0)
+#define PG8_LDB(dst, b, h) do { _Pragma("unroll") for (int n = 0; n < 2; ++n) PG8_LD8(dst[n], lds + PG8_SB(b, h) + boff + n * 2048); } while (0)
+#define PG8_F0(x) __builtin_bit_cast(bf16x8, __builtin_shufflevector(x, x, 0, 1, 2, 3))
+#define PG8_F1(x) __builtin_bit_cast(bf16x8, __builtin_shufflevector(x, x, 4, 5, 6, 7))
+#define PG8_MMA(ai, bj, At, Bt) do { __builtin_amdgcn_s_setprio(1); _Pragma("unroll") for (int m = 0; m < 4; ++m) _Pragma("unroll") for (int n = 0; n < 2; ++n) { \
+        if constexpr (FP8) asm volatile("v_mfma_scale_f32_16x16x128_f8f6f4 %0, %1, %2, %0, %3, %4 op_sel_hi:[0,0,0]" : "+v"(acc[ai][bj][m][n]) : "v"(Bt[n]), "v"(At[m]), "v"(scw_), "v"(sc1_));        \
+        else { acc[ai][bj][m][n] = __builtin_amdgcn_mfma_f32_16x16x32_bf16(PG8_F0(Bt[n]), PG8_F0(At[m]), acc[ai][bj][m][n], 0, 0, 0); \
+               acc[ai][bj][m][n] = __builtin_amdgcn_mfma_f32_16x16x32_bf16(PG8_F1(Bt[n]), PG8_F1(At[m]), acc[ai][bj][m][n], 0, 0, 0); } } \
+        __builtin_amdgcn_s_setprio(0); } while (0)
 #define PG8_WAIT_V(n) asm volatile("s_waitcnt vmcnt(" #n ")" ::: "memory")
 #define PG8_WAIT_L(n) asm volatile("s_waitcnt lgkmcnt(" #n ")" ::: "memory")
 #define PG8_BAR __builtin_amdgcn_s_barrier()
@@ -198,7 +270,7 @@
             for (int m = 0; m < 4; ++m)
 #pragma unroll
                 for (int n = 0; n < 2; ++n) acc[a][b][m][n] = (f32x4){0.f, 0.f, 0.f, 0.f};
-    bf16x8 At[4][2], B0[2][2], B1[2][2];
+    i32x8 At[4], B0[2], B1[2]; const int sc1_ = 0x7F7F7F7F, scw_ = 0x7A7A7A7A;
     const char* cA = (const char*)g.A + (size_t)cur.pm * tstep; const char* cB = (const char*)g.Bt + (size_t)cur.pn * tstep;
     if constexpr (SP2) {
         PG8_STAGE(PG8_SB(0, 0), cB, voffB); PG8_STAGE(PG8_SB(0, 1), cB + hstep, voffB); PG8_STAGE(PG8_SA(0, 0), cA, voffA); PG8_STAGE(PG8_SA(0, 1), cA + hstep, voffA);
@@ -216,6 +288,7 @@
     for (;;) {
         const bool has_next = S.next(ui + 1, nxt);
         const char* nA = has_next ? (const char*)g.A + (size_t)nxt.pm * tstep : cA; const char* nB = has_next ? (const char*)g.Bt + (size_t)nxt.pn * tstep : cB;
+#pragma clang loop unroll(disable)
         for (int t = 0; t < nt; t += 2) {
             const bool last = (t == nt - 2);
             const char* a1 = cA + (size_t)(t + 1) * kstep;
@@ -273,6 +346,9 @@
 #undef PG8_LDA
 #undef PG8_LDB
 #undef PG8_MMA
+#undef PG8_LD8
+#undef PG8_F0
+#undef PG8_F1
 #undef PG8_WAIT_V
 #undef PG8_WAIT_L
 #undef PG8_BAR
@@ -284,6 +360,7 @@
 constexpr int KB_OFF = 0, VB_OFF = 32768, TBL_OFF = 65536, OST_OFF = 68608, WS_OFF = OST_OFF + 8 * 4096, LDS_END = WS_OFF + 8 * 128;
 __device__ __forceinline__ int crow(int r, int hi) { return (r & 3) + 8 * (r >> 2) + 4 * hi; }
 #define ATT_WAIT_BAR() asm volatile("s_waitcnt vmcnt(0) lgkmcnt(0)\n\ts_barrier" ::: "memory")
+__device__ __forceinline__ int lane_id_v() { int l; asm volatile("v_mbcnt_lo_u32_b32 %0, -1, 0\n\tv_mbcnt_hi_u32_b32 %0, -1, %0" : "=v"(l)); return l; }
 __device__ __forceinline__ void glds16(const void* gsrc, unsigned lds_dst) { unsigned keep;
     asm volatile("s_mov_b32 %0, m0\n\ts_mov_b32 m0, %2\n\ts_nop 0\n\tglobal_load_lds_dwordx4 %1, off\n\ts_mov_b32 m0, %0" : "=&s"(keep) : "v"(gsrc), "s"(lds_dst) : "memory"); }
 
@@ -301,16 +378,24 @@
     { int t_ = tid; asm volatile("" : "+v"(t_));
       for (int i = t_; i < TBLA_N / 4; i += 512) ((LAS f32x4*)tbl)[i] = ((const f32x4*)U.tblg)[i]; }
     const unsigned lds0 = (unsigned)(uintptr_t)lds;
-#define ATT_DMA(t) do { int l_ = lane; asm volatile("" : "+v"(l_)); const int sl_ = (t) % 6; \
-        glds16(U.K + (size_t)l_ * 64 + wid * 8 + (size_t)(t) * 4096, (unsigned)__builtin_amdgcn_readfirstlane((int)(lds0 + S_KB + sl_ * 8192 + wid * 1024))); \
+#define ATT_DMA(t) do { const int l_ = lane_id_v(); const int sl_ = (t) % 6; \
+        glds16((const unsigned char*)U.K + ((size_t)(t) * 64 + l_) * 64 + (wid & 3) * 16, (unsigned)__builtin_amdgcn_readfirstlane((int)(lds0 + S_KB + sl_ * 8192 + (wid & 3) * 1024))); \
         glds16(U.V + (size_t)(16 * (wid & 3) + (l_ >> 2)) * 64 + (wid >> 2) * 32 + (l_ & 3) * 8 + (size_t)(t) * 4096, (unsigned)__builtin_amdgcn_readfirstlane((int)(lds0 + S_VB + sl_ * 8192 + wid * 1024))); } while (0)
     const int t_first = (U.i0 >> 1) - 2 > 0 ? (U.i0 >> 1) - 2 : 0, t_last = (U.i0 >> 1) + 4 * U.R - 1;
     int r = 0;
     int qt = U.i0 + wid;
-    bf16x8 qr[4], qn[4];
-#pragma unroll
-    for (int d0 = 0; d0 < 4; ++d0) { qr[d0] = *(const bf16x8*)(U.Q + (size_t)(qt * 32 + r32) * 64 + d0 * 16 + hi * 8);
-        qn[d0] = *(const bf16x8*)(U.Q + (size_t)((U.R > 1 ? qt + 8 : qt) * 32 + r32) * 64 + d0 * 16 + hi * 8); }
+#define BF_LO(x) __builtin_bit_cast(float, (unsigned)(unsigned short)(x) << 16)
+#define ST_Q8(dst8, src) do { _Pragma("unroll") for (int d0 = 0; d0 < 4; ++d0) { const bf16x8 a_ = src[d0]; \
+        dst8[2 * d0] = (int)pk4_fp8(BF_LO(a_[0]), BF_LO(a_[1]), BF_LO(a_[2]), BF_LO(a_[3])); dst8[2 * d0 + 1] = (int)pk4_fp8(BF_LO(a_[4]), BF_LO(a_[5]), BF_LO(a_[6]), BF_LO(a_[7])); } } while (0)
+#define MFMA8(a, b, c) __builtin_amdgcn_mfma_scale_f32_32x32x64_f8f6f4(a, b, c, 0, 0, 0, 0x7F7F7F7F, 0, 0x7F7F7F7F)
+    i32x8 q8;
+    { bf16x8 q0_[4];
+#pragma unroll
+      for (int d0 = 0; d0 < 4; ++d0) q0_[d0] = *(const bf16x8*)(U.Q + (size_t)(qt * 32 + r32) * 64 + d0 * 16 + hi * 8);
+      ST_Q8(q8, q0_); }
+#define ST_QDMA(qtile) do { const int l_ = lane_id_v(); _Pragma("unroll") for (int d0 = 0; d0 < 4; ++d0) \
+        glds16(U.Q + (size_t)((qtile) * 32 + (l_ & 31)) * 64 + d0 * 16 + (l_ >> 5) * 8, (unsigned)__builtin_amdgcn_readfirstlane((int)(lds0 + S_OST + wid * 4096 + d0 * 1024))); } while (0)
+    if (U.R > 1) ST_QDMA(qt + 8);
     ATT_DMA(t_first); ATT_DMA(t_first + 1);
     f32x16 o[2], ol; o[0] = (f32x16){0.f, 0.f, 0.f, 0.f, 0.f, 0.f, 0.f, 0.f, 0.f, 0.f, 0.f, 0.f, 0.f, 0.f, 0.f, 0.f}; o[1] = o[0]; ol = o[0];
     const int vb0 = (int)(unsigned)(uintptr_t)(lds + S_VB) + ((lane >> 4) & 1) * 32 + (lane & 3) * 8 + (4 * hi + ((lane & 15) >> 2)) * 64;
@@ -321,10 +406,9 @@
 #define ST_TILEH(tt, H0, H1) do { const int kbase_ = (tt) * 64, qrow_ = qt * 32 + r32, sl_ = (tt) % 6; \
         const LAS float* tp_ = tbl + (383 - (qrow_ - kbase_) + 4 * hi); f32x16 p0, p1; \
         _Pragma("unroll") for (int rr = 0; rr < 16; ++rr) { const int cc = (rr & 3) + 8 * (rr >> 2); if (H0) p0[rr] = tp_[cc]; if (H1) p1[rr] = tp_[cc + 32]; } \
-        const LAS unsigned char* kb_ = lds + S_KB + sl_ * 8192 + hi * 1024 + r32 * 16; \
-        _Pragma("unroll") for (int d0 = 0; d0 < 4; ++d0) { \
-            if (H0) { const bf16x8 kf0_ = *(const LAS bf16x8*)(kb_ + d0 * 2048); p0 = __builtin_amdgcn_mfma_f32_32x32x16_bf16(kf0_, qr[d0], p0, 0, 0, 0); } \
-            if (H1) { const bf16x8 kf1_ = *(const LAS bf16x8*)(kb_ + d0 * 2048 + 512); p1 = __builtin_amdgcn_mfma_f32_32x32x16_bf16(kf1_, qr[d0], p1, 0, 0, 0); } } \
+        const LAS unsigned char* kb_ = lds + S_KB + sl_ * 8192 + r32 * 16 + hi * 8; \
+        if (H0) { i32x8 k_; _Pragma("unroll") for (int d0 = 0; d0 < 4; ++d0) { const u32x2 x_ = *(const LAS u32x2*)(kb_ + d0 * 1024); k_[2 * d0] = (int)x_.x; k_[2 * d0 + 1] = (int)x_.y; } p0 = MFMA8(k_, q8, p0); } \
+        if (H1) { i32x8 k_; _Pragma("unroll") for (int d0 = 0; d0 < 4; ++d0) { const u32x2 x_ = *(const LAS u32x2*)(kb_ + d0 * 1024 + 512); k_[2 * d0] = (int)x_.x; k_[2 * d0 + 1] = (int)x_.y; } p1 = MFMA8(k_, q8, p1); } \
         _Pragma("unroll") for (int rr = 0; rr < 16; ++rr) { if (H0) p0[rr] = __builtin_amdgcn_exp2f(p0[rr]); if (H1) p1[rr] = __builtin_amdgcn_exp2f(p1[rr]); } \
         u32x4 pw[4]; \
         _Pragma("unroll") for (int k = 0; k < 2; ++k) { \
@@ -339,11 +423,11 @@
                 o[d0] = __builtin_amdgcn_mfma_f32_32x32x16_bf16(__builtin_bit_cast(bf16x8, pw[ks]), vf, o[d0], 0, 0, 0); } } } while (0)
 #define ST_TILE(tt) ST_TILEH(tt, true, true)
     int pend_qt = -1;
-#define ST_FLUSH() do { if (pend_qt >= 0) { \
-        { const float lv = wsl[r32]; float* lp = U.L + (size_t)(U.o_row0 + (pend_qt * 32 + r32) * U.o_rstride) * 8; if (hi == 0) *lp = lv; } \
-        _Pragma("unroll") for (int i = 0; i < 4; ++i) { const int row = i * 8 + (lane >> 3), ch = lane & 7; const u32x4 v = *(const LAS u32x4*)(stg + row * 64 + ch * 8); \
+#define ST_FLUSH() do { if (pend_qt >= 0) { const int lf_ = lane_id_v();        \
+        { const int rf_ = lf_ & 31; const float lv = wsl[rf_]; float* lp = U.L + (size_t)(U.o_row0 + (pend_qt * 32 + rf_) * U.o_rstride) * 8; if (lf_ < 32) *lp = lv; } \
+        _Pragma("unroll") for (int i = 0; i < 4; ++i) { const int row = i * 8 + (lf_ >> 3), ch = lf_ & 7; const u32x4 v = *(const LAS u32x4*)((LAS bf16_t*)(lds + S_OST) + wid * 2048 + row * 64 + ch * 8); \
             *(u32x4*)(U.O + (size_t)(U.o_row0 + (pend_qt * 32 + row) * U.o_rstride) * 512 + ch * 8) = v; } \
-        if (r + 1 < U.R) { _Pragma("unroll") for (int d0 = 0; d0 < 4; ++d0) qn[d0] = *(const bf16x8*)(U.Q + (size_t)((qt + 8) * 32 + r32) * 64 + d0 * 16 + hi * 8); } \
+        if (r + 1 < U.R) { asm volatile("s_waitcnt lgkmcnt(0)" ::: "memory"); ST_QDMA(qt + 8); } \
         pend_qt = -1; } } while (0)
     for (int t = t_first; t < t_last; t += 2) {
         if (t + 2 < t_last) { ATT_DMA(t + 2); ATT_DMA(t + 3); }
@@ -358,6 +442,12 @@
             else if (a0) { if (!odd && t == wend) ST_TILEH(t, true, false); else ST_TILE(t); }
             else if (a1) { if (odd && t + 1 == wend - 2) ST_TILEH(t + 1, false, true); else ST_TILE(t + 1); }
             if (wend == t || wend == t + 1) {
+                if (r + 1 < U.R) {
+                    bf16x8 qx_[4];
+#pragma unroll
+                    for (int d0 = 0; d0 < 4; ++d0) qx_[d0] = *(const LAS bf16x8*)(lds + S_OST + wid * 4096 + d0 * 1024 + lane_id_v() * 16);
+                    asm volatile("s_waitcnt lgkmcnt(0)" ::: "memory");
+                    ST_Q8(q8, qx_); }
 #pragma unroll
                 for (int rr = 0; rr < 16; ++rr) { const int orow = crow(rr, hi);
 #pragma unroll
@@ -365,8 +455,6 @@
                     if (r32 == 0) wsl[orow] = ol[rr]; }
                 pend_qt = qt; ++r; qt += 8;
                 o[0] = (f32x16){0.f, 0.f, 0.f, 0.f, 0.f, 0.f, 0.f, 0.f, 0.f, 0.f, 0.f, 0.f, 0.f, 0.f, 0.f, 0.f}; o[1] = o[0]; ol = o[0];
-#pragma unroll
-                for (int d0 = 0; d0 < 4; ++d0) qr[d0] = qn[d0];
             }
         }
         ATT_WAIT_BAR();
@@ -374,23 +462,30 @@
     ST_FLUSH();
     asm volatile("s_waitcnt vmcnt(0)" ::: "memory");
 #undef ST_FLUSH
+#undef ST_QDMA
+#undef ST_Q8
+#undef BF_LO
+#undef MFMA8
 #undef ATT_DMA
 #undef ST_TILE
 #undef ST_TILEH
 }
 
-constexpr int D_KB = 0, D_VB = 32768, D_TBL = 65536, D_KM = 82944, D_OST = 91136, D_END = D_OST + 8 * 4096;
+constexpr int D_KB = 0, D_VB = 49152, D_TBL = 98304, D_KM = D_TBL + 17408, D_OST = D_KM + 8192, D_END = D_OST + 8 * 4096;
 __device__ __forceinline__ void moba_pair(LAS unsigned char* lds, int p, const bf16_t* Qs, const bf16_t* Ks, const bf16_t* Vs, const float* tblg, const float* kmp0, const float* kmp1, bf16_t* O) {
     const int tid = threadIdx.x, lane = tid & 63, r32 = lane & 31, hi = lane >> 5; const int wid = __builtin_amdgcn_readfirstlane(tid >> 6);
     LAS float* tbl = (LAS float*)(lds + D_TBL);
     const int qbA = 2 * p, qbB = 2 * p + 1, NT = 8 * p + 8, NTA = 8 * p + 4;
+    const unsigned char* K8 = (const unsigned char*)Ks;
+    const unsigned char* V8 = (const unsigned char*)Vs;
     const unsigned lds0 = (unsigned)(uintptr_t)lds;
+    const unsigned char* const KV8 = (wid < 4) ? K8 : V8; const unsigned kvl = lds0 + ((wid < 4) ? D_KB : D_VB) + (wid & 3) * 1024;
 #define MD_DMA(t) do { int l_ = lane; asm volatile("" : "+v"(l_)); \
-        glds16(Ks + (size_t)l_ * 64 + wid * 8 + (size_t)(t) * 4096, (unsigned)__builtin_amdgcn_readfirstlane((int)(lds0 + D_KB + ((t) & 3) * 8192 + wid * 1024))); \
-        glds16(Vs + (size_t)(16 * (wid & 3) + (l_ >> 2)) * 64 + (wid >> 2) * 32 + (l_ & 3) * 8 + (size_t)(t) * 4096, (unsigned)__builtin_amdgcn_readfirstlane((int)(lds0 + D_VB + ((t) & 3) * 8192 + wid * 1024))); } while (0)
-    for (int i = tid; i < TBLB_N / 4; i += 512) ((LAS f32x4*)tbl)[i] = ((const f32x4*)tblg)[i];
+        glds16(KV8 + ((size_t)(t) * 64 + l_) * 64 + (wid & 3) * 16, (unsigned)__builtin_amdgcn_readfirstlane((int)(kvl + ((t) % 12) * 4096))); } while (0)
+    int tq_ = tid; asm volatile("" : "+v"(tq_));
+    for (int i = tq_; i < TBLB_N / 4; i += 512) ((LAS f32x4*)tbl)[i] = ((const f32x4*)tblg)[i];
     {   LAS bf16_t* kmh = (LAS bf16_t*)(lds + D_KM); LAS bf16_t* kml = kmh + 32 * 64;
-        for (int i = tid; i < 32 * 64; i += 512) { const int j = i >> 6, d = i & 63; float x = 0.f;
+        for (int i = tq_; i < 32 * 64; i += 512) { const int j = i >> 6, d = i & 63; float x = 0.f;
             if (j < qbB) x = (kmp0[(size_t)j * 1024 + d] + kmp1[(size_t)j * 1024 + d]) * (1.f / 256.f);
             const unsigned hb = cvtpk(x, 0.f) & 0xffffu; const float xl = x - bf2f((unsigned short)hb);
             kmh[i] = (bf16_t)hb; kml[i] = (bf16_t)(cvtpk(xl, 0.f) & 0xffffu); } }
@@ -399,9 +494,9 @@
     bf16x8 qrA[4], qrB[4];
 #pragma unroll
     for (int d0 = 0; d0 < 4; ++d0) { qrA[d0] = *(const bf16x8*)(Qs + (size_t)qrowA * 64 + d0 * 16 + hi * 8); qrB[d0] = *(const bf16x8*)(Qs + (size_t)qrowB * 64 + d0 * 16 + hi * 8); }
-    MD_DMA(0); MD_DMA(1);
+    MD_DMA(0); MD_DMA(1); MD_DMA(2); MD_DMA(3);
     ATT_WAIT_BAR();
-    MD_DMA(2);
+    MD_DMA(4); MD_DMA(5); MD_DMA(6); MD_DMA(7);
     unsigned selA = 0u, selB = 0u;
 #define MD_GATE(SEL, QR, QB) do { f32x16 g0 = {0.f, 0.f, 0.f, 0.f, 0.f, 0.f, 0.f, 0.f, 0.f, 0.f, 0.f, 0.f, 0.f, 0.f, 0.f, 0.f}; \
         const LAS unsigned char* kb_ = lds + D_KM + r32 * 128 + hi * 16; \
@@ -415,83 +510,105 @@
         SEL |= 1u << (QB); } while (0)
     MD_GATE(selA, qrA, qbA);
     MD_GATE(selB, qrB, qbB);
-    LAS unsigned char* qal = lds + D_OST + wid * 4096 + lane * 16;
-#pragma unroll
-    for (int d0 = 0; d0 < 4; ++d0) *(LAS bf16x8*)(qal + d0 * 1024) = qrA[d0];
-#define QA(d0) (*(const LAS bf16x8*)(qal + (d0) * 1024))
-#define QB_(d0) qrB[d0]
+    i32x8 q8A, q8B;
+#pragma unroll
+    for (int d0 = 0; d0 < 4; ++d0) {
+#define BF_LO(x) __builtin_bit_cast(float, (unsigned)(unsigned short)(x) << 16)
+        const bf16x8 a_ = qrA[d0], b_ = qrB[d0];
+#define BF_L4(x) (4.f * BF_LO(x))
+        const unsigned a0_ = pk4_fp8(BF_L4(a_[0]), BF_L4(a_[1]), BF_L4(a_[2]), BF_L4(a_[3])), a1_ = pk4_fp8(BF_L4(a_[4]), BF_L4(a_[5]), BF_L4(a_[6]), BF_L4(a_[7]));
+        const unsigned b0_ = pk4_fp8(BF_L4(b_[0]), BF_L4(b_[1]), BF_L4(b_[2]), BF_L4(b_[3])), b1_ = pk4_fp8(BF_L4(b_[4]), BF_L4(b_[5]), BF_L4(b_[6]), BF_L4(b_[7]));
+#undef BF_L4
+#undef BF_LO
+        q8A[2 * d0] = (int)a0_; q8A[2 * d0 + 1] = (int)a1_; q8B[2 * d0] = (int)b0_; q8B[2 * d0 + 1] = (int)b1_; }
+#define QA q8A
+#define QB_ q8B
+#define MFMA8(a, b, c) __builtin_amdgcn_mfma_scale_f32_32x32x64_f8f6f4(a, b, c, 0, 0, 0, 0x7F7F7F7F, 0, 0x7F7F7F7F)
     const int vb0 = (int)(unsigned)(uintptr_t)(lds + D_VB) + ((lane >> 4) & 1) * 32 + (lane & 3) * 8 + (4 * hi + ((lane & 15) >> 2)) * 64;
-    f32x16 oA[2], oB[2]; float olA = 0.f, olB = 0.f; oA[0] = (f32x16){0.f, 0.f, 0.f, 0.f, 0.f, 0.f, 0.f, 0.f, 0.f, 0.f, 0.f, 0.f, 0.f, 0.f, 0.f, 0.f}; oA[1] = oA[0]; oB[0] = oA[0]; oB[1] = oA[0];
+    f32x16 lacc = (f32x16){0.f, 0.f, 0.f, 0.f, 0.f, 0.f, 0.f, 0.f, 0.f, 0.f, 0.f, 0.f, 0.f, 0.f, 0.f, 0.f};
+    const int o1A_ = (r32 < 16) ? 0x38383838 : 0, o1B_ = (r32 < 16) ? 0 : 0x38383838;
+    const i32x8 onesA = {o1A_, o1A_, o1A_, o1A_, o1A_, o1A_, o1A_, o1A_}, onesB = {o1B_, o1B_, o1B_, o1B_, o1B_, o1B_, o1B_, o1B_};
+    f32x16 oA[2], oB[2]; oA[0] = (f32x16){0.f, 0.f, 0.f, 0.f, 0.f, 0.f, 0.f, 0.f, 0.f, 0.f, 0.f, 0.f, 0.f, 0.f, 0.f, 0.f}; oA[1] = oA[0]; oB[0] = oA[0]; oB[1] = oA[0];
 #define MD_QK(P0, P1, SEL, QROW, QR, t) do { const int kb_ = 64 * (t); const bool sel_ = (SEL >> ((t) >> 2)) & 1u; \
         const int base_ = sel_ ? (4095 - (QROW - kb_) + 4 * hi) : (4096 + 4 * hi); const LAS float* tp_ = tbl + base_; \
         _Pragma("unroll") for (int r = 0; r < 16; ++r) { const int cc = (r & 3) + 8 * (r >> 2); P0[r] = tp_[cc]; P1[r] = tp_[cc + 32]; } \
-        const LAS unsigned char* kq_ = lds + D_KB + ((t) & 3) * 8192 + hi * 1024 + r32 * 16; \
-        _Pragma("unroll") for (int d0 = 0; d0 < 4; ++d0) { const bf16x8 kf0_ = *(const LAS bf16x8*)(kq_ + d0 * 2048), kf1_ = *(const LAS bf16x8*)(kq_ + d0 * 2048 + 512); \
-            const bf16x8 qf_ = QR(d0); P0 = __builtin_amdgcn_mfma_f32_32x32x16_bf16(kf0_, qf_, P0, 0, 0, 0); P1 = __builtin_amdgcn_mfma_f32_32x32x16_bf16(kf1_, qf_, P1, 0, 0, 0); } } while (0)
-#define MD_EXP(PW, P0, P1, OL) do { float s_ = 0.f; \
-        _Pragma("unroll") for (int r = 0; r < 16; ++r) { P0[r] = __builtin_amdgcn_exp2f(P0[r]); P1[r] = __builtin_amdgcn_exp2f(P1[r]); s_ += P0[r] + P1[r]; } OL += s_; \
-        _Pragma("unroll") for (int k = 0; k < 2; ++k) { PW[k] = (u32x4){cvtpk(P0[8 * k], P0[8 * k + 1]), cvtpk(P0[8 * k + 2], P0[8 * k + 3]), cvtpk(P0[8 * k + 4], P0[8 * k + 5]), cvtpk(P0[8 * k + 6], P0[8 * k + 7])}; \
-            PW[2 + k] = (u32x4){cvtpk(P1[8 * k], P1[8 * k + 1]), cvtpk(P1[8 * k + 2], P1[8 * k + 3]), cvtpk(P1[8 * k + 4], P1[8 * k + 5]), cvtpk(P1[8 * k + 6], P1[8 * k + 7])}; } } while (0)
-#define MD_PV(OO, PW, t) do { const int vb_ = vb0 + ((t) & 3) * 8192; \
-        _Pragma("unroll") for (int d0 = 0; d0 < 2; ++d0) { s16x4 vlo[4], vhi[4]; \
-            _Pragma("unroll") for (int ks = 0; ks < 4; ++ks) { vlo[ks] = __builtin_bit_cast(s16x4, __builtin_amdgcn_ds_read_tr16_b64_v4i16((LAS s16x4*)(uintptr_t)(unsigned)(vb_ + d0 * 4096 + ks * 1024))); \
-                                                             vhi[ks] = __builtin_bit_cast(s16x4, __builtin_amdgcn_ds_read_tr16_b64_v4i16((LAS s16x4*)(uintptr_t)(unsigned)(vb_ + d0 * 4096 + ks * 1024 + 512))); } \
-            _Pragma("unroll") for (int ks = 0; ks < 4; ++ks) { const bf16x8 vf = (bf16x8){vlo[ks][0], vlo[ks][1], vlo[ks][2], vlo[ks][3], vhi[ks][0], vhi[ks][1], vhi[ks][2], vhi[ks][3]}; \
-                OO[d0] = __builtin_amdgcn_mfma_f32_32x32x16_bf16(__builtin_bit_cast(bf16x8, PW[ks]), vf, OO[d0], 0, 0, 0); } } } while (0)
+        const LAS unsigned char* kq_ = lds + D_KB + ((t) % 12) * 4096 + r32 * 16 + hi * 8; \
+        i32x8 k0_, k1_; \
+        _Pragma("unroll") for (int d0 = 0; d0 < 4; ++d0) { const u32x2 x0_ = *(const LAS u32x2*)(kq_ + d0 * 1024), x1_ = *(const LAS u32x2*)(kq_ + d0 * 1024 + 512); \
+            k0_[2 * d0] = (int)x0_.x; k0_[2 * d0 + 1] = (int)x0_.y; k1_[2 * d0] = (int)x1_.x; k1_[2 * d0 + 1] = (int)x1_.y; } \
+        P0 = MFMA8(k0_, QR, P0); P1 = MFMA8(k1_, QR, P1); } while (0)
+#define U8X4(a, b, c, d) __builtin_amdgcn_cvt_pk_u8_f32(d, 3, __builtin_amdgcn_cvt_pk_u8_f32(c, 2, __builtin_amdgcn_cvt_pk_u8_f32(b, 1, __builtin_amdgcn_cvt_pk_u8_f32(a, 0, 0u))))
+#define MD_EXP(PW, P0, P1, OL) do { \
+        _Pragma("unroll") for (int g = 0; g < 4; ++g) { const unsigned x_ = U8X4(P0[4 * g], P0[4 * g + 1], P0[4 * g + 2], P0[4 * g + 3]), y_ = U8X4(P1[4 * g], P1[4 * g + 1], P1[4 * g + 2], P1[4 * g + 3]); \
+            const u32x2 sw_ = __builtin_amdgcn_permlane32_swap(x_, y_, false, false); PW[2 * g] = (int)sw_.x; PW[2 * g + 1] = (int)sw_.y; } \
+        lacc = MFMA8P(PW, OL, lacc); } while (0)
+#define MD_EXPX(PW, P0, P1, OL) do { \
+        _Pragma("unroll") for (int r = 0; r < 16; ++r) { P0[r] = __builtin_amdgcn_exp2f(P0[r] * 0.25f - 15.f); P1[r] = __builtin_amdgcn_exp2f(P1[r] * 0.25f - 15.f); } \
+        _Pragma("unroll") for (int g = 0; g < 4; ++g) { const unsigned x_ = pk4_bf8(P0[4 * g], P0[4 * g + 1], P0[4 * g + 2], P0[4 * g + 3]), y_ = pk4_bf8(P1[4 * g], P1[4 * g + 1], P1[4 * g + 2], P1[4 * g + 3]); \
+            const u32x2 sw_ = __builtin_amdgcn_permlane32_swap(x_, y_, false, false); PW[2 * g] = (int)sw_.x; PW[2 * g + 1] = (int)sw_.y; } \
+        lacc = MFMA8P(PW, OL, lacc); } while (0)
+#define MFMA8P(a, b, c) __builtin_amdgcn_mfma_scale_f32_32x32x64_f8f6f4(a, b, c, 1, 0, 0, 0x70707070, 0, 0x7F7F7F7F)
+#define MD_VF(VF, d0, t) do { const LAS unsigned char* vq_ = lds + D_VB + ((t) % 12) * 4096 + (r32 + 32 * (d0)) * 16 + hi * 2048; \
+        const u32x4 c0_ = *(const LAS u32x4*)vq_, c1_ = *(const LAS u32x4*)(vq_ + 1024); \
+        VF[0] = (int)c0_.x; VF[1] = (int)c0_.y; VF[2] = (int)c0_.z; VF[3] = (int)c0_.w; VF[4] = (int)c1_.x; VF[5] = (int)c1_.y; VF[6] = (int)c1_.z; VF[7] = (int)c1_.w; } while (0)
+#define MD_PV(OO, PW, t) do { _Pragma("unroll") for (int d0 = 0; d0 < 2; ++d0) { i32x8 vf_; MD_VF(vf_, d0, t); OO[d0] = MFMA8P(PW, vf_, OO[d0]); } } while (0)
 #define MD_SB() __builtin_amdgcn_sched_barrier(0)
-    for (int t = 0; t < NT; ++t) {
-        const bool dma = (t + 3 < NT);
-        if (dma) MD_DMA(t + 3);
+    for (int t0 = 0; t0 < NT; t0 += 4) {
+        const bool dma = (t0 + 8 < NT);
+        if (dma) { MD_DMA(t0 + 8); MD_DMA(t0 + 9); MD_DMA(t0 + 10); MD_DMA(t0 + 11); }
+#pragma unroll
+        for (int tt = 0; tt < 4; ++tt) { const int t = t0 + tt;
         const bool needA = (t < NTA) && (t - 8 * p <= (qt >> 1)), needB = (t < NTA) || (t - NTA <= (qt >> 1));
         if (needA) {
-            f32x16 a0, a1, b0, b1; u32x4 pwa[4], pwb[4];
+            f32x16 a0, a1, b0, b1; i32x8 pwa, pwb;
             { const int kb_ = 64 * t; const bool sa_ = (selA >> (t >> 2)) & 1u, sb_ = (selB >> (t >> 2)) & 1u;
               const LAS float* ta_ = tbl + (sa_ ? (4095 - (qrowA - kb_) + 4 * hi) : (4096 + 4 * hi)); const LAS float* tb_ = tbl + (sb_ ? (4095 - (qrowB - kb_) + 4 * hi) : (4096 + 4 * hi));
 #pragma unroll
               for (int r = 0; r < 16; ++r) { const int cc = (r & 3) + 8 * (r >> 2); a0[r] = ta_[cc]; a1[r] = ta_[cc + 32]; b0[r] = tb_[cc]; b1[r] = tb_[cc + 32]; }
-              const LAS unsigned char* kq_ = lds + D_KB + (t & 3) * 8192 + hi * 1024 + r32 * 16;
-#pragma unroll
-              for (int d0 = 0; d0 < 4; ++d0) { const bf16x8 kf0_ = *(const LAS bf16x8*)(kq_ + d0 * 2048), kf1_ = *(const LAS bf16x8*)(kq_ + d0 * 2048 + 512); const bf16x8 qa_ = QA(d0), qb_ = qrB[d0];
-                  a0 = __builtin_amdgcn_mfma_f32_32x32x16_bf16(kf0_, qa_, a0, 0, 0, 0); a1 = __builtin_amdgcn_mfma_f32_32x32x16_bf16(kf1_, qa_, a1, 0, 0, 0);
-                  b0 = __builtin_amdgcn_mfma_f32_32x32x16_bf16(kf0_, qb_, b0, 0, 0, 0); b1 = __builtin_amdgcn_mfma_f32_32x32x16_bf16(kf1_, qb_, b1, 0, 0, 0); } }
-            MD_EXP(pwa, a0, a1, olA); MD_EXP(pwb, b0, b1, olB);
-            { const int vb_ = vb0 + (t & 3) * 8192;
-#pragma unroll
-              for (int d0 = 0; d0 < 2; ++d0) { s16x4 vlo[4], vhi[4];
-#pragma unroll
-                  for (int ks = 0; ks < 4; ++ks) { vlo[ks] = __builtin_bit_cast(s16x4, __builtin_amdgcn_ds_read_tr16_b64_v4i16((LAS s16x4*)(uintptr_t)(unsigned)(vb_ + d0 * 4096 + ks * 1024)));
-                                                   vhi[ks] = __builtin_bit_cast(s16x4, __builtin_amdgcn_ds_read_tr16_b64_v4i16((LAS s16x4*)(uintptr_t)(unsigned)(vb_ + d0 * 4096 + ks * 1024 + 512))); }
-#pragma unroll
-                  for (int ks = 0; ks < 4; ++ks) { const bf16x8 vf = (bf16x8){vlo[ks][0], vlo[ks][1], vlo[ks][2], vlo[ks][3], vhi[ks][0], vhi[ks][1], vhi[ks][2], vhi[ks][3]};
-                      oA[d0] = __builtin_amdgcn_mfma_f32_32x32x16_bf16(__builtin_bit_cast(bf16x8, pwa[ks]), vf, oA[d0], 0, 0, 0);
-                      oB[d0] = __builtin_amdgcn_mfma_f32_32x32x16_bf16(__builtin_bit_cast(bf16x8, pwb[ks]), vf, oB[d0], 0, 0, 0); } } }
+              const LAS unsigned char* kq_ = lds + D_KB + (t % 12) * 4096 + r32 * 16 + hi * 8;
+              i32x8 k0_, k1_;
+#pragma unroll
+              for (int d0 = 0; d0 < 4; ++d0) { const u32x2 x0_ = *(const LAS u32x2*)(kq_ + d0 * 1024), x1_ = *(const LAS u32x2*)(kq_ + d0 * 1024 + 512);
+                  k0_[2 * d0] = (int)x0_.x; k0_[2 * d0 + 1] = (int)x0_.y; k1_[2 * d0] = (int)x1_.x; k1_[2 * d0 + 1] = (int)x1_.y; }
+              a0 = MFMA8(k0_, q8A, a0); a1 = MFMA8(k1_, q8A, a1); b0 = MFMA8(k0_, q8B, b0); b1 = MFMA8(k1_, q8B, b1); }
+            if (p == 0) MD_EXPX(pwa, a0, a1, onesA); else MD_EXP(pwa, a0, a1, onesA);
+            MD_EXP(pwb, b0, b1, onesB);
+#pragma unroll
+            for (int d0 = 0; d0 < 2; ++d0) { i32x8 vf_; MD_VF(vf_, d0, t); oA[d0] = MFMA8P(pwa, vf_, oA[d0]); oB[d0] = MFMA8P(pwb, vf_, oB[d0]); }
         } else if (needB) {
-            f32x16 b0, b1; u32x4 pwb[4];
-            MD_QK(b0, b1, selB, qrowB, QB_, t); MD_EXP(pwb, b0, b1, olB); MD_PV(oB, pwb, t);
-        }
-        if (t + 3 < NT) asm volatile("s_waitcnt vmcnt(4) lgkmcnt(0)\n\ts_barrier" ::: "memory");
-        else if (t + 2 < NT) asm volatile("s_waitcnt vmcnt(2) lgkmcnt(0)\n\ts_barrier" ::: "memory");
+            f32x16 b0, b1; i32x8 pwb;
+            MD_QK(b0, b1, selB, qrowB, QB_, t); MD_EXP(pwb, b0, b1, onesB); MD_PV(oB, pwb, t);
+        }
+            __builtin_amdgcn_sched_barrier(0);
+        }
+        if (dma) asm volatile("s_waitcnt vmcnt(4) lgkmcnt(0)\n\ts_barrier" ::: "memory");
         else ATT_WAIT_BAR();
     }
     LAS bf16_t* stg = (LAS bf16_t*)(lds + D_OST) + wid * 2048;
     LAS float* wsf = (LAS float*)(lds + D_KM) + wid * 64;
-#define MD_OUT(OO, OL, QB) do { { float l_ = OL + __shfl_xor(OL, 32); if (hi == 0) wsf[r32] = __builtin_amdgcn_rcpf(l_); } asm volatile("s_waitcnt lgkmcnt(0)" ::: "memory"); \
-        _Pragma("unroll") for (int r = 0; r < 16; ++r) { const int orow = crow(r, hi); const float sc = wsf[orow]; \
-            _Pragma("unroll") for (int d0 = 0; d0 < 2; ++d0) stg[orow * 64 + d0 * 32 + r32] = (bf16_t)(cvtpk(OO[d0][r] * sc, 0.f) & 0xffffu); } \
+#define MD_OUT(OO, OL, QB) do { const int lo_ = lane_id_v(), r3_ = lo_ & 31, h3_ = lo_ >> 5;        \
+        if (r3_ == (OL)) { _Pragma("unroll") for (int r = 0; r < 16; ++r) wsf[crow(r, h3_)] = __builtin_amdgcn_rcpf(lacc[r]); } asm volatile("s_waitcnt lgkmcnt(0)" ::: "memory"); \
+        _Pragma("unroll") for (int r = 0; r < 16; ++r) { const int orow = crow(r, h3_); const float sc = wsf[orow]; \
+            _Pragma("unroll") for (int d0 = 0; d0 < 2; ++d0) stg[orow * 64 + d0 * 32 + r3_] = (bf16_t)(cvtpk(OO[d0][r] * sc, 0.f) & 0xffffu); } \
         asm volatile("s_waitcnt lgkmcnt(0)" ::: "memory"); \
-        _Pragma("unroll") for (int i = 0; i < 4; ++i) { const int row = i * 8 + (lane >> 3), ch = lane & 7; const u32x4 v = *(const LAS u32x4*)(stg + row * 64 + ch * 8); \
+        _Pragma("unroll") for (int i = 0; i < 4; ++i) { const int row = i * 8 + (lo_ >> 3), ch = lo_ & 7; const u32x4 v = *(const LAS u32x4*)(stg + row * 64 + ch * 8); \
             *(u32x4*)(O + (size_t)((QB) * 256 + qt * 32 + row) * 1024 + ch * 8) = v; } \
         asm volatile("s_waitcnt lgkmcnt(0)" ::: "memory"); } while (0)
-    MD_OUT(oA, olA, qbA);
-    MD_OUT(oB, olB, qbB);
+    MD_OUT(oA, 0, qbA);
+    MD_OUT(oB, 16, qbB);
     ATT_WAIT_BAR();
 #undef MD_DMA
 #undef MD_GATE
 #undef MD_QK
 #undef MD_EXP
+#undef MD_EXPX
+#undef U8X4
 #undef MD_PV
+#undef MD_VF
+#undef MFMA8P
 #undef MD_SB
 #undef QA
+#undef MFMA8
 #undef QB_
 #undef MD_OUT
 }
@@ -513,6 +630,8 @@
 constexpr size_t W_QKV0 = WS_W, W_O0 = W_QKV0 + 9 * MiB, W_QKV1 = W_O0 + 1 * MiB, W_O1 = W_QKV1 + 6 * MiB, W_UP0 = W_O1 + 2 * MiB, W_UP1 = W_UP0 + 8 * MiB, W_DN0 = W_UP1 + 8 * MiB, W_DN1 = W_DN0 + 8 * MiB;
 constexpr size_t WS_HB = 56 * MiB;
 constexpr size_t WS_OG = 56 * MiB;
+constexpr size_t WS_HB8 = 88 * MiB;
+constexpr size_t WS_W8 = 248 * MiB;
 constexpr size_t WS_QKV = 104 * MiB;
 constexpr size_t WS_O0 = 104 * MiB;
 constexpr size_t WS_O1 = 200 * MiB;
@@ -521,7 +640,7 @@
 static_assert(W_DN1 + 8 * MiB == WS_HB && WS_H + 128 * MiB <= WS_END && WS_QKV + 144 * MiB <= WS_END, "d_ws map");
 constexpr int CW_BAR = 4096;
 constexpr int RING_BYTES = 131072, LDS_BYTES = 163840, LDSCTL_OFF = LDS_BYTES - 512, MISC_OFF = LDSCTL_OFF + 320;
-static_assert(att::S_END <= LDSCTL_OFF && att::D_END <= RING_BYTES, "attention LDS");
+static_assert(att::S_END <= LDSCTL_OFF && att::D_END <= LDSCTL_OFF, "attention LDS");
 
 typedef GAS unsigned gu32;
 #define RLX_AGENT __ATOMIC_RELAXED, __HIP_MEMORY_SCOPE_AGENT
@@ -596,7 +715,7 @@
     for (int o = 1; o < 64; o <<= 1) v = fmaxf(v, __shfl_xor(v, o));
     return v;
 }
-__device__ __forceinline__ void p0_transpose_item(const float* W, int K, int N, bf16_t* WT, const float* gain, bool perm, LAS float* scr, int item, int lane) {
+__device__ __forceinline__ void p0_transpose_item(const float* W, int K, int N, bf16_t* WT, const float* gain, bool perm, LAS float* scr, int item, int lane, unsigned char* WT8 = nullptr, int n8 = 0) {
     const int nblk = N / 32, kb = item / nblk, nb = item % nblk, k0 = 64 * kb, n0 = 32 * nb;
     const int kr = lane >> 3, c4 = (lane & 7) * 4;
     f32x4 v[8]; float gs[8];
@@ -609,8 +728,10 @@
     const int orow0 = perm ? ((n0 & ~255) + ((n0 >> 5) & 1) * 128 + ((n0 >> 6) & 3) * 32) : n0;
 #pragma unroll
     for (int j = 0; j < 4; ++j) { const int n = (lane >> 3) + 8 * j; const LAS float* s = scr + (8 * c) * 33 + n;
-        u32x4 o; o.x = cvtpk(s[0 * 33], s[1 * 33]); o.y = cvtpk(s[2 * 33], s[3 * 33]); o.z = cvtpk(s[4 * 33], s[5 * 33]); o.w = cvtpk(s[6 * 33], s[7 * 33]);
-        *(u32x4*)(WT + (size_t)(orow0 + n) * K + k0 + 8 * c) = o; }
+        if (n0 < n8) { u32x2 o8; o8.x = pk4_fp8(s[0 * 33] * 32.f, s[1 * 33] * 32.f, s[2 * 33] * 32.f, s[3 * 33] * 32.f); o8.y = pk4_fp8(s[4 * 33] * 32.f, s[5 * 33] * 32.f, s[6 * 33] * 32.f, s[7 * 33] * 32.f);
+            *(u32x2*)(WT8 + (size_t)(orow0 + n) * K + k0 + 8 * c) = o8; }
+        { u32x4 o; o.x = cvtpk(s[0 * 33], s[1 * 33]); o.y = cvtpk(s[2 * 33], s[3 * 33]); o.z = cvtpk(s[4 * 33], s[5 * 33]); o.w = cvtpk(s[6 * 33], s[7 * 33]);
+            *(u32x4*)(WT + (size_t)(orow0 + n) * K + k0 + 8 * c) = o; } }
     asm volatile("s_waitcnt lgkmcnt(0)" ::: "memory");
 }
 __device__ __forceinline__ int t5_bucket(int n) {
@@ -652,11 +773,11 @@
     constexpr int I0 = (DM / 64) * (NQKV0 / 32), I1 = (NO0 / 64) * (DM / 32), I2 = (DM / 64) * (NQKV1 / 32), I3 = (NO1 / 64) * (DM / 32), I4 = (DM / 64) * (FF / 32), I5 = (FF / 64) * (DM / 32);
     constexpr int NITEMS_A = I0 + I1, NITEMS = NITEMS_A + I4 + I5 + I2 + I3 + I4 + I5;
 #define P0_ITEM(it_) do { int r = (it_); LAS float* scr_ = (LAS float*)(lds + wave * 16384); \
-        if (r < I0) { p0_transpose_item(a_w_qkv, DM, NQKV0, (bf16_t*)(ws + W_QKV0), norm_mix, true, scr_, r, lane); break; } r -= I0; \
+        if (r < I0) { p0_transpose_item(a_w_qkv, DM, NQKV0, (bf16_t*)(ws + W_QKV0), norm_mix, true, scr_, r, lane, ws + WS_W8, 4608); break; } r -= I0; \
         if (r < I1) { p0_transpose_item(a_w_o, NO0, DM, (bf16_t*)(ws + W_O0), nullptr, false, scr_, r, lane); break; } r -= I1; \
         if (r < I4) { p0_transpose_item(ffn_w1, DM, FF, (bf16_t*)(ws + W_UP0), norm_ffn, false, scr_, r, lane); break; } r -= I4; \
         if (r < I5) { p0_transpose_item(ffn_w2, FF, DM, (bf16_t*)(ws + W_DN0), nullptr, false, scr_, r, lane); break; } r -= I5; \
-        if (r < I2) { p0_transpose_item(b_w_qkv, DM, NQKV1, (bf16_t*)(ws + W_QKV1), norm_mix + DM, true, scr_, r, lane); break; } r -= I2; \
+        if (r < I2) { p0_transpose_item(b_w_qkv, DM, NQKV1, (bf16_t*)(ws + W_QKV1), norm_mix + DM, (r % (NQKV1 / 32)) < 64  , scr_, r, lane); break; } r -= I2; \
         if (r < I3) { p0_transpose_item(b_w_o, NO1, DM, (bf16_t*)(ws + W_O1), nullptr, false, scr_, r, lane); break; } r -= I3; \
         if (r < I4) { p0_transpose_item(ffn_w1 + (size_t)DM * FF, DM, FF, (bf16_t*)(ws + W_UP1), norm_ffn + DM, false, scr_, r, lane); break; } r -= I4; \
         p0_transpose_item(ffn_w2 + (size_t)FF * DM, FF, DM, (bf16_t*)(ws + W_DN1), nullptr, false, scr_, r, lane); } while (0)
@@ -676,7 +797,9 @@
                 s[q] = wave_sum(s[q]);
 #pragma unroll
                 for (int j = 0; j < 2; ++j) { u32x4 w; w.x = cvtpk(v[q][2 * j][0], v[q][2 * j][1]); w.y = cvtpk(v[q][2 * j][2], v[q][2 * j][3]); w.z = cvtpk(v[q][2 * j + 1][0], v[q][2 * j + 1][1]); w.w = cvtpk(v[q][2 * j + 1][2], v[q][2 * j + 1][3]);
-                    *(u32x4*)(HB + (size_t)(m + q) * DM + 512 * j + 8 * lane) = w; }
+                    if (((m + q) & 4095) < 256) *(u32x4*)(HB + (size_t)(m + q) * DM + 512 * j + 8 * lane) = w;
+                    u32x2 w8; w8.x = pk4_fp8(v[q][2 * j][0], v[q][2 * j][1], v[q][2 * j][2], v[q][2 * j][3]); w8.y = pk4_fp8(v[q][2 * j + 1][0], v[q][2 * j + 1][1], v[q][2 * j + 1][2], v[q][2 * j + 1][3]);
+                    *(u32x2*)(ws + WS_HB8 + (size_t)(m + q) * DM + 512 * j + 8 * lane) = w8; }
                 if (lane == 0) *(f32x4*)(ssp + (size_t)(m + q) * 4) = (f32x4){s[q], 0.f, 0.f, 0.f};
             }
         }
@@ -688,21 +811,25 @@
             const float refB = (8.f * wave_max(fabsf(b_q_gain[lane])) * wave_max(fabsf(b_k_gain[lane])) + mb) * LOG2E;
             const int gt = vcu * 512 + tid, NGT = G * 512;
             for (int e = gt; e < 16 * TBLB_N; e += NGT) { const int h = e / TBLB_N, idx = e % TBLB_N, dist = 4095 - idx;
-                tblB[e] = (dist < 0) ? NEGV : rel_bias[t5_bucket(dist) * 24 + h] * LOG2E - refB; }
+                tblB[e] = (dist < 0) ? NEGV : 4.f * (rel_bias[t5_bucket(dist) * 24 + h] * LOG2E - refB) + 116.f; }
             for (int e = gt; e < 24 * TBLA_N; e += NGT) { const int col = e / TBLA_N, idx = e % TBLA_N, dist = 383 - idx, g = col >> 3;
                 tblA[e] = (dist < 0 || dist > 128) ? NEGV : rel_bias[t5_bucket(dist << (2 * g)) * 24 + col] * LOG2E - refA; }
         }
         if (BOTH(0)) GRID_BAR();
     }
     if (IN(1)) {
-        pg8::Gemm g{HB, (const bf16_t*)(ws + W_QKV0), MTOK, NQKV0, DM}; pg8::StaticOrder S; S.init(MTOK, NQKV0, G, bx);
-        pg8::EpiQKV E{0, ssp, a_q_gain, a_k_gain, QKV, nullptr};
-        pg8::gemm_phase<pg8::EpiQKV, pg8::StaticOrder, true, true>(lds, g, S, E);
         {
-            const int nun = (MTOK / 256) * (NQKV0 / 256), full = nun % G, nidle = full ? G - full : G;
-            if (bx >= full || full == 0) { const int iw = ((full ? bx - full : bx) * NWAVES + wave), NIW = nidle * NWAVES;
-                for (int it = NITEMS_A + iw; it < NITEMS; it += NIW) P0_ITEM(it); }
-        }
+            pg8::Gemm g{(const bf16_t*)(ws + WS_HB8), (const bf16_t*)(ws + WS_W8), MTOK, 4608, DM / 2}; pg8::SkipFirstPanelOrder S; S.init(G, bx);
+            pg8::EpiQKV E{0, ssp, a_q_gain, a_k_gain, QKV, nullptr, 0};
+            pg8::gemm_phase<pg8::EpiQKV, pg8::SkipFirstPanelOrder, true, true, true>(lds, g, S, E); }
+        {
+            pg8::Gemm g{HB, (const bf16_t*)(ws + W_QKV0), MTOK, 4608, DM}; pg8::FirstPanelOrder S; S.init(G, bx);
+            pg8::EpiQKV E{0, ssp, a_q_gain, a_k_gain, QKV, nullptr, 0};
+            pg8::gemm_phase<pg8::EpiQKV, pg8::FirstPanelOrder, true, true>(lds, g, S, E); }
+        {
+            const int lo = 1080 % G, hi_ = G - 72;
+            if (bx >= lo && bx < hi_) { const int iw = (bx - lo) * NWAVES + wave, NIW = (hi_ - lo) * NWAVES;
+                for (int it = NITEMS_A + iw; it < NITEMS; it += NIW) P0_ITEM(it); } }
         if (BOTH(1)) GRID_BAR();
     }
     if (IN(2)) {
@@ -718,7 +845,7 @@
             const int sh = 2 * g, dil = 1 << sh, Lg = SEQ >> sh, hh = sq & 7, vb = sq >> 3, b = vb >> sh, c = vb & (dil - 1);
             att::StreamDesc U;
             const size_t seqoff = (size_t)sq * Lg * 64;
-            U.Q = QKV + (size_t)(0 * 3 + g) * ((size_t)MTOK * 512) + seqoff; U.K = QKV + (size_t)(1 * 3 + g) * ((size_t)MTOK * 512) + seqoff; U.V = QKV + (size_t)(2 * 3 + g) * ((size_t)MTOK * 512) + seqoff;
+            U.Q = QKV + (size_t)(0 * 3 + g) * ((size_t)MTOK * 512) + seqoff; U.K = (const bf16_t*)((const unsigned char*)(QKV + (size_t)(1 * 3 + g) * ((size_t)MTOK * 512)) + seqoff);       U.V = QKV + (size_t)(2 * 3 + g) * ((size_t)MTOK * 512) + seqoff;
             U.i0 = i0; U.R = R; U.tblg = tblA + (size_t)(g * 8 + hh) * TBLA_N;
             U.O = OG + (size_t)g * ((size_t)MTOK * 512) + hh * 64; U.o_row0 = b * SEQ + c; U.o_rstride = dil;
             U.L = la + (size_t)g * ((size_t)MTOK * 8) + hh;
@@ -757,9 +884,13 @@
     UP_PHASE(5, W_UP0)
     DN_PHASE(6, W_DN0, 1)
     if (IN(7)) {
-        pg8::Gemm g{HB, (const bf16_t*)(ws + W_QKV1), MTOK, NQKV1, DM}; pg8::StaticOrder S; S.init(MTOK, NQKV1, G, bx);
-        pg8::EpiQKV E{1, ssp, b_q_gain, b_k_gain, QKV, kmp};
-        pg8::gemm_phase<pg8::EpiQKV, pg8::StaticOrder, true, true>(lds, g, S, E);
+        {
+            constexpr long PANEL = 256l * DM * 2;
+            constexpr int VT_PM0 = (int)(((long)(W_QKV1 + (size_t)2048 * DM * 2) - (long)WS_HB) / PANEL), VT_PN0 = (int)(((long)WS_HB - (long)W_QKV1) / PANEL);
+            static_assert((long)WS_HB + (long)VT_PM0 * PANEL == (long)(W_QKV1 + (size_t)2048 * DM * 2) && (long)W_QKV1 + (long)VT_PN0 * PANEL == (long)WS_HB && VT_PN0 > 8, "V^T unit offsets");
+            pg8::Gemm g{HB, (const bf16_t*)(ws + W_QKV1), MTOK, 2048, DM}; pg8::QKVTOrder S; S.init(MTOK, G, bx, VT_PM0, VT_PN0);
+            pg8::EpiQKVT E{pg8::EpiQKV{1, ssp, b_q_gain, b_k_gain, QKV, kmp}, pg8::EpiVT{ssp, (unsigned char*)(QKV + (size_t)2 * MTOK * 1024)}, VT_PM0, VT_PN0};
+            pg8::gemm_phase<pg8::EpiQKVT, pg8::QKVTOrder, true, true>(lds, g, S, E); }
         if (BOTH(7)) GRID_BAR();
     }
     if (IN(8)) {
@@ -770,7 +901,7 @@
             else { const int uid = vcu * per + i; if (uid >= 512) break; bh = uid >> 3; p = uid & 7; }
             const int b = bh >> 4, h = bh & 15;
             const size_t seqoff = (size_t)bh * SEQ * 64;
-            att::moba_pair(lds, p, QKV + seqoff, QKV + (size_t)MTOK * 1024 + seqoff, QKV + (size_t)2 * MTOK * 1024 + seqoff, tblB + (size_t)h * TBLB_N,
+            att::moba_pair(lds, p, QKV + seqoff, (const bf16_t*)((const unsigned char*)(QKV + (size_t)MTOK * 1024) + seqoff), (const bf16_t*)((const unsigned char*)(QKV + (size_t)2 * MTOK * 1024) + seqoff), tblB + (size_t)h * TBLB_N,
                            kmp + (((size_t)0 * BATCH + b) * 16 * 16 + h) * 64, kmp + (((size_t)1 * BATCH + b) * 16 * 16 + h) * 64, O1 + (size_t)(b * SEQ) * 1024 + h * 64);
         }
         if (BOTH(8)) GRID_BAR();
```

Measured after the change: 944.9 us. -9.7%, faster.
